# Kernel optimization log

Hardware: AMD Instinct MI355X
Metric: run time of the kernel (lower is better)

## Reference

```python
"""Hybrid streaming-encoder trunk: DEPTH layers, YOCO-style dual path.

Layers [0, DEPTH//2) use mixer A (chunk-causal gated linear attention, GLA);
layers [DEPTH//2, DEPTH) use mixer B (forgetting attention, FoX) reading ONE
shared K/V + forget-gate stream computed from the residual stream right after
the last A layer. Every layer is a macaron block:
  x += 1/2 SwiGLU(rmsnorm(x))
  x += W_out [main-mixer heads | 4 memory cross-attention heads](rmsnorm(x))
  x += 1/2 SwiGLU(rmsnorm(x))
Inputs : x (BATCH, SEQ, D_MODEL), mem (BATCH, 256, D_MODEL), weights.
Output : (BATCH, SEQ, D_MODEL).
"""
import jax, jax.numpy as jnp
from jax import lax
import numpy as np

D_MODEL = 2048
BATCH = 8
SEQ = 4096
DEPTH = 4

CHUNK = 64
Q_BLOCK = 128
HEAD_DIM = 128
MEM_TOKENS = 256
MEM_HEADS = 4
MEM_W = MEM_HEADS * HEAD_DIM
MIX_W = D_MODEL
MAIN_W = MIX_W - MEM_W
GLA_HEADS = 4
GLA_KEY = MAIN_W // 2
GLA_HK = GLA_KEY // GLA_HEADS
GLA_HV = MAIN_W // GLA_HEADS
GLA_GATE_RANK = 16
GLA_GATE_NORMALIZER = 16.0
FOX_HEADS = MAIN_W // HEAD_DIM
D_FF = 256 * ((8 * D_MODEL // 3 + 255) // 256)
A_IN = 2 * GLA_KEY + MAIN_W + GLA_GATE_RANK + MAIN_W + MEM_W
B_IN = 2 * MAIN_W + MEM_W
KV_SHARED = 2 * MAIN_W + FOX_HEADS
EPS = 1e-6


def _rmsnorm(x, g):
    xf = x.astype(jnp.float32)
    y = xf * lax.rsqrt(jnp.mean(xf * xf, axis=-1, keepdims=True) + EPS)
    return (y * g.astype(jnp.float32)).astype(x.dtype)


def _swiglu(h, w1, w3, w2):
    return (jax.nn.silu(h @ w1) * (h @ w3)) @ w2


def _gla_chunk_causal(q, k, v, log_a):
    """Chunk-causal GLA. q,k,log_a: (B,S,H,dk); v: (B,S,H,dv).
    State S_c = diag(prod_chunk a) S_{c-1} + sum_{s in c} (k_s * prod_{s<j<=end} a_j)^T v_s;
    every frame of chunk c reads o_t = q_t S_c (its whole chunk and all earlier ones)."""
    b, s, h, dk = q.shape
    dv = v.shape[-1]
    n = s // CHUNK

    def to_chunks(t):
        return jnp.moveaxis(t.reshape(b, n, CHUNK, h, t.shape[-1]), 1, 0)

    qc, kc, vc = to_chunks(q), to_chunks(k), to_chunks(v)
    cum = jnp.cumsum(to_chunks(log_a), axis=2)
    total = cum[:, :, -1:]
    k_dec = (kc.astype(jnp.float32) * jnp.exp(total - cum)).astype(k.dtype)
    a_chunk = jnp.exp(total[:, :, 0])

    def step(state, inp):
        q_c, k_c, v_c, a_c = inp
        state = a_c[..., None] * state + jnp.einsum(
            'bchk,bchv->bhkv', k_c, v_c, preferred_element_type=jnp.float32)
        out = jnp.einsum('bchk,bhkv->bchv', q_c.astype(jnp.float32), state)
        return state, out.astype(v_c.dtype)

    state0 = jnp.zeros((b, h, dk, dv), jnp.float32)
    _, o = lax.scan(step, state0, (qc, k_dec, vc, a_chunk))
    return jnp.moveaxis(o, 0, 1).reshape(b, s, h, dv)


def _forgetting_attention(q, k, v, cum_log_f):
    """FoX: softmax(q.k/sqrt(d) + c[t] - c[s]) over s <= t, c = cumsum log f.
    q,k,v: (B,S,H,D); cum_log_f: (B,H,S) float32. Swept in 128-query blocks,
    each block reads only the key prefix up to its last query."""
    b, s, h, d = q.shape
    scale = d ** -0.5
    outs = []
    for i in range(s // Q_BLOCK):
        q0 = i * Q_BLOCK
        q1 = q0 + Q_BLOCK
        logits = jnp.einsum('bqhd,bkhd->bhqk', q[:, q0:q1], k[:, :q1],
                            preferred_element_type=jnp.float32) * scale
        logits = logits + cum_log_f[:, :, q0:q1, None] - cum_log_f[:, :, None, :q1]
        causal = (q0 + jnp.arange(Q_BLOCK))[:, None] >= jnp.arange(q1)[None, :]
        p = jax.nn.softmax(jnp.where(causal, logits, -jnp.inf), axis=-1)
        outs.append(jnp.einsum('bhqk,bkhd->bqhd', p.astype(v.dtype), v[:, :q1]))
    return jnp.concatenate(outs, axis=1)


def _memory_attention(qm, mk, mv):
    """Cross-attention into memory tokens. qm: (B,S,Hm,D); mk,mv: (B,M,Hm,D)."""
    logits = jnp.einsum('bshd,bmhd->bhsm', qm, mk,
                        preferred_element_type=jnp.float32) * (qm.shape[-1] ** -0.5)
    p = jax.nn.softmax(logits, axis=-1)
    return jnp.einsum('bhsm,bmhd->bshd', p.astype(mv.dtype), mv)


def setup_inputs(seed: int = 0) -> dict:
    key = jax.random.key(seed)
    ks = jax.random.split(key, 32)
    f32 = jnp.float32
    n_a = DEPTH // 2
    n_b = DEPTH - n_a

    def w(k, shape, fan_in, scale=1.0):
        return jax.random.normal(k, shape, f32) * (scale * fan_in ** -0.5)

    def gain(k, shape):
        return 1.0 + 0.05 * jax.random.normal(k, shape, f32)

    return {
        "x": jax.random.normal(ks[0], (BATCH, SEQ, D_MODEL), f32),
        "mem": jax.random.normal(ks[1], (BATCH, MEM_TOKENS, D_MODEL), f32),
        "ffn_norm": gain(ks[2], (DEPTH, 2, D_MODEL)),
        "ffn_w1": w(ks[3], (DEPTH, 2, D_MODEL, D_FF), D_MODEL),
        "ffn_w3": w(ks[4], (DEPTH, 2, D_MODEL, D_FF), D_MODEL),
        "ffn_w2": w(ks[5], (DEPTH, 2, D_FF, D_MODEL), D_FF),
        "mix_norm": gain(ks[6], (DEPTH, D_MODEL)),
        "mem_norm": gain(ks[7], (DEPTH, D_MODEL)),
        "w_mem_kv": w(ks[8], (DEPTH, D_MODEL, 2 * MEM_W), D_MODEL),
        "mem_q_norm": gain(ks[9], (DEPTH, HEAD_DIM)),
        "mem_k_norm": gain(ks[10], (DEPTH, HEAD_DIM)),
        "w_out": w(ks[11], (DEPTH, MIX_W, D_MODEL), MIX_W),
        "a_w_in": w(ks[12], (n_a, D_MODEL, A_IN), D_MODEL),
        "a_w_gate_up": w(ks[13], (n_a, GLA_GATE_RANK, GLA_KEY), GLA_GATE_RANK),
        "a_b_gate": 0.1 * jax.random.normal(ks[14], (n_a, GLA_KEY), f32),
        "a_out_norm": gain(ks[15], (n_a, GLA_HV)),
        "b_w_in": w(ks[16], (n_b, D_MODEL, B_IN), D_MODEL),
        "b_q_norm": gain(ks[17], (n_b, HEAD_DIM)),
        "kv_norm": gain(ks[18], (D_MODEL,)),
        "w_kv": w(ks[19], (D_MODEL, KV_SHARED), D_MODEL),
        "b_f": jax.random.uniform(ks[20], (FOX_HEADS,), f32, 1.0, 5.0),
        "k_norm": gain(ks[21], (HEAD_DIM,)),
    }


def reference(x, mem, ffn_norm, ffn_w1, ffn_w3, ffn_w2, mix_norm, mem_norm,
              w_mem_kv, mem_q_norm, mem_k_norm, w_out, a_w_in, a_w_gate_up,
              a_b_gate, a_out_norm, b_w_in, b_q_norm, kv_norm, w_kv, b_f, k_norm):
    bsz, seq, _ = x.shape
    n_a = a_w_in.shape[0]
    a_split = list(np.cumsum([GLA_KEY, GLA_KEY, MAIN_W, GLA_GATE_RANK, MAIN_W]))
    b_split = [MAIN_W, 2 * MAIN_W]
    ks_shared = vs_shared = cum_shared = None

    for l in range(DEPTH):
        if l == n_a:
            hs = _rmsnorm(x, kv_norm)
            k_s, v_s, f_s = jnp.split(hs @ w_kv, b_split, axis=-1)
            ks_shared = _rmsnorm(k_s.reshape(bsz, seq, FOX_HEADS, HEAD_DIM), k_norm)
            vs_shared = v_s.reshape(bsz, seq, FOX_HEADS, HEAD_DIM)
            log_f = jax.nn.log_sigmoid((f_s + b_f).astype(jnp.float32))
            cum_shared = jnp.moveaxis(jnp.cumsum(log_f, axis=1), 1, 2)

        x = x + 0.5 * _swiglu(_rmsnorm(x, ffn_norm[l, 0]), ffn_w1[l, 0],
                              ffn_w3[l, 0], ffn_w2[l, 0])

        h = _rmsnorm(x, mix_norm[l])
        if l < n_a:
            q, k, v, lr, g, qm = jnp.split(h @ a_w_in[l], a_split, axis=-1)
            q = q.reshape(bsz, seq, GLA_HEADS, GLA_HK) * (GLA_HK ** -0.5)
            k = k.reshape(bsz, seq, GLA_HEADS, GLA_HK)
            v = v.reshape(bsz, seq, GLA_HEADS, GLA_HV)
            log_a = jax.nn.log_sigmoid(
                (lr @ a_w_gate_up[l] + a_b_gate[l]).astype(jnp.float32)) / GLA_GATE_NORMALIZER
            log_a = log_a.reshape(bsz, seq, GLA_HEADS, GLA_HK)
            o = _gla_chunk_causal(q, k, v, log_a)
            o = _rmsnorm(o, a_out_norm[l]) * jax.nn.silu(g.reshape(bsz, seq, GLA_HEADS, GLA_HV))
        else:
            j = l - n_a
            q, g, qm = jnp.split(h @ b_w_in[j], b_split, axis=-1)
            q = _rmsnorm(q.reshape(bsz, seq, FOX_HEADS, HEAD_DIM), b_q_norm[j])
            o = _forgetting_attention(q, ks_shared, vs_shared, cum_shared)
            o = o * jax.nn.sigmoid(g.reshape(bsz, seq, FOX_HEADS, HEAD_DIM))
        o = o.reshape(bsz, seq, MAIN_W)

        mh = _rmsnorm(mem, mem_norm[l])
        mkv = (mh @ w_mem_kv[l]).reshape(bsz, mem.shape[1], 2, MEM_HEADS, HEAD_DIM)
        mk = _rmsnorm(mkv[:, :, 0], mem_k_norm[l])
        mv = mkv[:, :, 1]
        qm = _rmsnorm(qm.reshape(bsz, seq, MEM_HEADS, HEAD_DIM), mem_q_norm[l])
        mo = _memory_attention(qm, mk, mv).reshape(bsz, seq, MEM_W)

        x = x + jnp.concatenate([o, mo], axis=-1) @ w_out[l]

        x = x + 0.5 * _swiglu(_rmsnorm(x, ffn_norm[l, 1]), ffn_w1[l, 1],
                              ffn_w3[l, 1], ffn_w2[l, 1])
    return x
```

## Files before the change

kernel.hip:

```cpp
#include <hip/hip_runtime.h>
#include <cstdio>
#include <cstdint>
__device__ __forceinline__ int lane_id_v() { int l; asm volatile("v_mbcnt_lo_u32_b32 %0, -1, 0\n\tv_mbcnt_hi_u32_b32 %0, -1, %0" : "=v"(l)); return l; }
namespace pg8 {
#define PG8_LAS __attribute__((address_space(3)))
typedef unsigned short bf16_t;
typedef short bf16x8 __attribute__((ext_vector_type(8)));
typedef float f32x4 __attribute__((ext_vector_type(4)));
typedef unsigned u32x4 __attribute__((ext_vector_type(4)));
constexpr int BM = 256, BK = 64, HALF = 128, HTB = HALF * BK * 2  , STAGE_BYTES = 8 * HTB, NXCD = 8, WGM = 8;

__host__ __device__ __forceinline__ int lds_byte(int r, int c) { const int st = (r >> 4) * 2 + (c >> 5), rr = r & 15, cc = c & 31, ob = rr * 64 + cc * 2; return st * 1024 + (ob ^ (((ob >> 9) & 1) << 5)); }
__host__ __device__ __forceinline__ void stage_rc(int b, int& R, int& C) { const int st = b / 1024, sb = b % 1024, swz = sb ^ (((sb >> 9) & 1) << 5); R = (st >> 1) * 16 + swz / 64; C = (st & 1) * 32 + (swz % 64) / 2; }
__host__ __device__ __forceinline__ int perm32(int rho) { const int n = rho >> 4, i = rho & 15; return 8 * (i >> 2) + 4 * n + (i & 3); }

struct Unit { int pm, pn; };
struct Gemm { const bf16_t* A; const bf16_t* Bt; int M, N, K; };

struct StaticOrder {
    int nM, nN, nwg, G, c;
    __host__ __device__ void init(int M, int N, int G_, int c_) { nM = M / BM; nN = N / BM; nwg = nM * nN; G = G_; c = c_; }
    __host__ __device__ bool next(int i, Unit& u) const {
        const long L = (long)i * G + c; if (L >= nwg) return false;
        int wgid = (int)L; { const int q = nwg / NXCD, r = nwg % NXCD, xcd = wgid % NXCD, off = wgid / NXCD; wgid = (xcd < r ? xcd * (q + 1) : r * (q + 1) + (xcd - r) * q) + off; }
        const int nig = WGM * nN, gid = wgid / nig, fm = gid * WGM, gsz = (nM - fm) < WGM ? (nM - fm) : WGM;
        u.pm = fm + ((wgid % nig) % gsz); u.pn = (wgid % nig) / gsz; return true;
    }
    __device__ __forceinline__ void a_ready(const Unit&) const {}
    __device__ __forceinline__ void done(const Unit&) const {}
};

__device__ __forceinline__ unsigned cvt_pk_bf16(float lo, float hi) { unsigned r; asm volatile("v_cvt_pk_bf16_f32 %0, %1, %2" : "=v"(r) : "v"(lo), "v"(hi)); return r; }
typedef float f32x2 __attribute__((ext_vector_type(2)));
__device__ __forceinline__ f32x2 gelu_pk(f32x2 v) {
    const f32x2 av = __builtin_elementwise_abs(v), d = av * 0.2316418882f + 1.0f;
    f32x2 t; t.x = __builtin_amdgcn_rcpf(d.x); t.y = __builtin_amdgcn_rcpf(d.y);
    f32x2 q = t * 0.5307027145f + (-0.7265760135f); q = q * t + 0.7107068705f; q = q * t + (-0.142248368f); q = q * t + 0.127414796f; q = q * t;
    const f32x2 s = (v * v) * (-0.72134752044f);
    f32x2 e; e.x = __builtin_amdgcn_exp2f(s.x); e.y = __builtin_amdgcn_exp2f(s.y);
    const f32x2 m = v * (q * e), r = v - m;
    f32x2 o; o.x = v.x < 0.f ? m.x : r.x; o.y = v.y < 0.f ? m.y : r.y; return o;
}

template <int ACT  > struct EpiBf16 {
    static constexpr bool PERM = true, AFTER_DRAIN = false; static_assert(ACT == 0 || ACT == 1, "EpiBf16: ACT is 0 (none) or 1 (gelu_pk)");
    bf16_t* O; int ldc; const float* bias; int split_cols; size_t split_stride; float scale0;
    __device__ __forceinline__ void operator()(const f32x4 (&acc)[2][2][4][2], const Unit& u, int wr, int wc, int fr, int fq) const {
        const int row0 = u.pm * BM + wr * 64 + fr; int colt = u.pn * BM; bf16_t* base = O;
        float sc = 1.f; if (split_cols) { const int t = colt / split_cols; base += (size_t)t * split_stride; colt -= t * split_cols; if (t == 0) sc = scale0; }
        const int col0 = colt + wc * 32 + 8 * fq, bcol0 = u.pn * BM + wc * 32 + 8 * fq;
        f32x4 bv[2][2];
#pragma unroll
        for (int bj = 0; bj < 2; ++bj)
#pragma unroll
            for (int n = 0; n < 2; ++n) bv[bj][n] = bias ? *(const f32x4*)(bias + bcol0 + bj * HALF + 4 * n) : (f32x4){0.f, 0.f, 0.f, 0.f};
#pragma unroll
        for (int ai = 0; ai < 2; ++ai)
#pragma unroll
            for (int m = 0; m < 4; ++m) { bf16_t* rowp = base + (size_t)(row0 + ai * HALF + m * 16) * ldc + col0;
#pragma unroll
                for (int bj = 0; bj < 2; ++bj) { f32x4 v0 = acc[ai][bj][m][0] + bv[bj][0], v1 = acc[ai][bj][m][1] + bv[bj][1];
                    if (ACT == 1) { f32x2 a = gelu_pk((f32x2){v0[0], v0[1]}), b = gelu_pk((f32x2){v0[2], v0[3]}), c = gelu_pk((f32x2){v1[0], v1[1]}), d = gelu_pk((f32x2){v1[2], v1[3]});
                        v0 = (f32x4){a.x, a.y, b.x, b.y}; v1 = (f32x4){c.x, c.y, d.x, d.y}; }
                    v0 = v0 * sc; v1 = v1 * sc; u32x4 w; w.x = cvt_pk_bf16(v0[0], v0[1]); w.y = cvt_pk_bf16(v0[2], v0[3]); w.z = cvt_pk_bf16(v1[0], v1[1]); w.w = cvt_pk_bf16(v1[2], v1[3]);
                    *(u32x4*)(rowp + bj * HALF) = w; } }
    }
};

__device__ __forceinline__ unsigned pkbf(float lo, float hi) {
    typedef __bf16 bf2_t __attribute__((ext_vector_type(2))); typedef float fl2_t __attribute__((ext_vector_type(2)));
    fl2_t v = {lo, hi}; bf2_t r = __builtin_convertvector(v, bf2_t); return __builtin_bit_cast(unsigned, r);
}
__device__ __forceinline__ float silu_f(float x) { return x * __builtin_amdgcn_rcpf(1.0f + __builtin_amdgcn_exp2f(-1.4426950408889634f * x)); }

struct EpiSwiGLU {
    static constexpr bool PERM = true, AFTER_DRAIN = false;
    bf16_t* O; int ldc;
    __device__ __forceinline__ void operator()(const f32x4 (&acc)[2][2][4][2], const Unit& u, int wr, int wc, int fr, int fq) const {
        const int row0 = u.pm * BM + wr * 64 + fr, col0 = u.pn * HALF + wc * 32 + 8 * fq;
#pragma unroll
        for (int ai = 0; ai < 2; ++ai)
#pragma unroll
            for (int m = 0; m < 4; ++m) { bf16_t* rowp = O + (size_t)(row0 + ai * HALF + m * 16) * ldc + col0;
                const f32x4 g0 = acc[ai][0][m][0], g1 = acc[ai][0][m][1], u0 = acc[ai][1][m][0], u1 = acc[ai][1][m][1];
                u32x4 w;
                w.x = pkbf(silu_f(g0[0]) * u0[0], silu_f(g0[1]) * u0[1]); w.y = pkbf(silu_f(g0[2]) * u0[2], silu_f(g0[3]) * u0[3]);
                w.z = pkbf(silu_f(g1[0]) * u1[0], silu_f(g1[1]) * u1[1]); w.w = pkbf(silu_f(g1[2]) * u1[2], silu_f(g1[3]) * u1[3]);
                *(u32x4*)rowp = w; }
    }
};
struct EpiResAdd {
    static constexpr bool PERM = false, AFTER_DRAIN = false;
    const float* base; float* out; int ldc; float scale;
    __device__ __forceinline__ void operator()(const f32x4 (&acc)[2][2][4][2], const Unit& u, int wr, int wc, int fr, int fq) const {
        const int row0 = u.pm * BM + wr * 64 + fr, col0 = u.pn * BM + wc * 32 + 4 * fq;
#pragma unroll
        for (int ai = 0; ai < 2; ++ai) {
            f32x4 b[4][2][2];
#pragma unroll
            for (int m = 0; m < 4; ++m) { const size_t off = (size_t)(row0 + ai * HALF + m * 16) * ldc + col0;
#pragma unroll
                for (int bj = 0; bj < 2; ++bj)
#pragma unroll
                    for (int n = 0; n < 2; ++n) b[m][bj][n] = *(const f32x4*)(base + off + bj * HALF + n * 16); }
#pragma unroll
            for (int m = 0; m < 4; ++m) { const size_t off = (size_t)(row0 + ai * HALF + m * 16) * ldc + col0;
#pragma unroll
                for (int bj = 0; bj < 2; ++bj)
#pragma unroll
                    for (int n = 0; n < 2; ++n) *(f32x4*)(out + off + bj * HALF + n * 16) = b[m][bj][n] + acc[ai][bj][m][n] * scale; }
            asm volatile("" ::: "memory"); }
    }
};
struct EpiF32 {
    static constexpr bool PERM = false, AFTER_DRAIN = false;
    float* C; int ldc;
    __device__ __forceinline__ void operator()(const f32x4 (&acc)[2][2][4][2], const Unit& u, int wr, int wc, int fr, int fq) const {
        const int row0 = u.pm * BM + wr * 64 + fr, col0 = u.pn * BM + wc * 32 + 4 * fq;
#pragma unroll
        for (int ai = 0; ai < 2; ++ai)
#pragma unroll
            for (int m = 0; m < 4; ++m) { float* rowp = C + (size_t)(row0 + ai * HALF + m * 16) * ldc + col0;
#pragma unroll
                for (int bj = 0; bj < 2; ++bj)
#pragma unroll
                    for (int n = 0; n < 2; ++n) *(f32x4*)(rowp + bj * HALF + n * 16) = acc[ai][bj][m][n]; }
    }
};
struct EpiB16 {
    static constexpr bool PERM = true, AFTER_DRAIN = false;
    bf16_t* O; int ldc;
    __device__ __forceinline__ void operator()(const f32x4 (&acc)[2][2][4][2], const Unit& u, int wr, int wc, int fr, int fq) const {
        const int row0 = u.pm * BM + wr * 64 + fr, col0 = u.pn * BM + wc * 32 + 8 * fq;
#pragma unroll
        for (int ai = 0; ai < 2; ++ai)
#pragma unroll
            for (int m = 0; m < 4; ++m) { bf16_t* rowp = O + (size_t)(row0 + ai * HALF + m * 16) * ldc + col0;
#pragma unroll
                for (int bj = 0; bj < 2; ++bj) { const f32x4 v0 = acc[ai][bj][m][0], v1 = acc[ai][bj][m][1];
                    u32x4 w; w.x = pkbf(v0[0], v0[1]); w.y = pkbf(v0[2], v0[3]); w.z = pkbf(v1[0], v1[1]); w.w = pkbf(v1[2], v1[3]);
                    *(u32x4*)(rowp + bj * HALF) = w; } }
    }
};
struct EpiKV {
    static constexpr bool PERM = true, AFTER_DRAIN = false;
    bf16_t* O; int ldc; float* F;
    __device__ __forceinline__ void operator()(const f32x4 (&acc)[2][2][4][2], const Unit& u, int wr, int wc, int fr, int fq) const {
        const int row0 = u.pm * BM + wr * 64 + fr;
        if (u.pn < 12) {
            const int col0 = u.pn * BM + wc * 32 + 8 * fq;
#pragma unroll
            for (int ai = 0; ai < 2; ++ai)
#pragma unroll
                for (int m = 0; m < 4; ++m) { bf16_t* rowp = O + (size_t)(row0 + ai * HALF + m * 16) * ldc + col0;
#pragma unroll
                    for (int bj = 0; bj < 2; ++bj) { const f32x4 v0 = acc[ai][bj][m][0], v1 = acc[ai][bj][m][1];
                        u32x4 w; w.x = pkbf(v0[0], v0[1]); w.y = pkbf(v0[2], v0[3]); w.z = pkbf(v1[0], v1[1]); w.w = pkbf(v1[2], v1[3]);
                        *(u32x4*)(rowp + bj * HALF) = w; } }
        } else if (wc == 0 && fq < 2) {
#pragma unroll
            for (int ai = 0; ai < 2; ++ai)
#pragma unroll
                for (int m = 0; m < 4; ++m) { float* rowp = F + (size_t)(row0 + ai * HALF + m * 16) * 16 + 8 * fq;
                    *(f32x4*)(rowp) = acc[ai][0][m][0]; *(f32x4*)(rowp + 4) = acc[ai][0][m][1]; }
        }
    }
};
template <class Epi, class Sched, bool ALIGN_EPI = false, bool SP2 = false>
__device__ __forceinline__ void gemm_phase(PG8_LAS unsigned char* lds, const Gemm g, const Sched& S, const Epi& E, const int wave_in) {
    const int tid_l = wave_in * 64 + lane_id_v();
    const int tid = tid_l, wid = wave_in, lane = tid & 63, wr = wid >> 2, wc = wid & 3, fr = lane & 15, fq = lane >> 4;
    const int K = g.K, nt = K / BK;
    unsigned voffA[2], voffB[2];
#pragma unroll
    for (int i = 0; i < 2; ++i) { int R, C; stage_rc(tid * 16 + i * 8192, R, C); const int Rb = Epi::PERM ? ((R & ~31) + perm32(R & 31)) : R;
        voffA[i] = (unsigned)(R * K + C) * 2u; voffB[i] = (unsigned)(Rb * K + C) * 2u; }
    const size_t kstep = (size_t)(BK * 2);
    const size_t hstep = (size_t)HALF * K * 2;
    const size_t tstep = 2 * hstep;
    const unsigned ldsw = (unsigned)wid * 1024u;
    const int aoff = lds_byte(wr * 64 + fr, fq * 8), boff = lds_byte(wc * 32 + fr, fq * 8);
#define PG8_SA(b, h) (((b) * 2 + (h)) * HTB)
#define PG8_SB(b, h) ((4 + (b) * 2 + (h)) * HTB)
#define PG8_STAGE(bufoff, gbase, voff) do { _Pragma("unroll") for (int _i = 0; _i < 2; ++_i) \
        __builtin_amdgcn_global_load_lds((const unsigned*)((const char*)(gbase) + (voff)[_i]), (PG8_LAS unsigned*)(lds + (bufoff) + ldsw + _i * 8192), 16, 0, 0); } while (0)
#define PG8_LDA(dst, b, h) do { _Pragma("unroll") for (int m = 0; m < 4; ++m) _Pragma("unroll") for (int k = 0; k < 2; ++k) dst[m][k] = *(const PG8_LAS bf16x8*)(lds + PG8_SA(b, h) + aoff + m * 2048 + k * 1024); } while (0)
#define PG8_LDB(dst, b, h) do { _Pragma("unroll") for (int n = 0; n < 2; ++n) _Pragma("unroll") for (int k = 0; k < 2; ++k) dst[n][k] = *(const PG8_LAS bf16x8*)(lds + PG8_SB(b, h) + boff + n * 2048 + k * 1024); } while (0)
#define PG8_MMA(ai, bj, At, Bt) do { __builtin_amdgcn_s_setprio(1); _Pragma("unroll") for (int m = 0; m < 4; ++m) _Pragma("unroll") for (int n = 0; n < 2; ++n) _Pragma("unroll") for (int k = 0; k < 2; ++k) \
        acc[ai][bj][m][n] = __builtin_amdgcn_mfma_f32_16x16x32_bf16(Bt[n][k], At[m][k], acc[ai][bj][m][n], 0, 0, 0); __builtin_amdgcn_s_setprio(0); } while (0)
#define PG8_WAIT_V(n) asm volatile("s_waitcnt vmcnt(" #n ")" ::: "memory")
#define PG8_WAIT_L(n) asm volatile("s_waitcnt lgkmcnt(" #n ")" ::: "memory")
#define PG8_BAR __builtin_amdgcn_s_barrier()
#define PG8_SCHED __builtin_amdgcn_sched_barrier(0)
    Unit cur, nxt; int ui = 0;
    if (!S.next(0, cur)) return;
    f32x4 acc[2][2][4][2];
#pragma unroll
    for (int a = 0; a < 2; ++a)
#pragma unroll
        for (int b = 0; b < 2; ++b)
#pragma unroll
            for (int m = 0; m < 4; ++m)
#pragma unroll
                for (int n = 0; n < 2; ++n) acc[a][b][m][n] = (f32x4){0.f, 0.f, 0.f, 0.f};
    bf16x8 At[4][2], B0[2][2], B1[2][2];
    const char* cA = (const char*)g.A + (size_t)cur.pm * tstep; const char* cB = (const char*)g.Bt + (size_t)cur.pn * tstep;
    S.a_ready(cur);
    if constexpr (SP2) {
        PG8_STAGE(PG8_SB(0, 0), cB, voffB); PG8_STAGE(PG8_SB(0, 1), cB + hstep, voffB); PG8_STAGE(PG8_SA(0, 0), cA, voffA); PG8_STAGE(PG8_SA(0, 1), cA + hstep, voffA);
        if (wr == 1) PG8_BAR;
        PG8_WAIT_V(2); PG8_BAR;
        PG8_STAGE(PG8_SB(1, 0), cB + kstep, voffB); PG8_STAGE(PG8_SA(1, 0), cA + kstep, voffA); PG8_STAGE(PG8_SB(1, 1), cB + hstep + kstep, voffB);
        PG8_WAIT_V(6); PG8_BAR;
    } else {
        PG8_STAGE(PG8_SB(0, 0), cB, voffB); PG8_STAGE(PG8_SA(0, 0), cA, voffA); PG8_STAGE(PG8_SB(0, 1), cB + hstep, voffB); PG8_STAGE(PG8_SA(0, 1), cA + hstep, voffA);
        if (wr == 1) PG8_BAR;
        PG8_WAIT_V(4); PG8_BAR;
        PG8_STAGE(PG8_SB(1, 0), cB + kstep, voffB); PG8_STAGE(PG8_SA(1, 0), cA + kstep, voffA); PG8_STAGE(PG8_SB(1, 1), cB + hstep + kstep, voffB);
        PG8_WAIT_V(6); PG8_BAR;
    }
    for (;;) {
        const bool has_next = S.next(ui + 1, nxt);
        const char* nA = has_next ? (const char*)g.A + (size_t)nxt.pm * tstep : cA; const char* nB = has_next ? (const char*)g.Bt + (size_t)nxt.pn * tstep : cB;
        for (int t = 0; t < nt; t += 2) {
            const bool last = (t == nt - 2);
            const char* a1 = cA + (size_t)(t + 1) * kstep;
            const char* a2 = last ? nA : cA + (size_t)(t + 2) * kstep; const char* b2 = last ? nB : cB + (size_t)(t + 2) * kstep;
            const char* a3 = a2 + kstep; const char* b3 = b2 + kstep;
            if (last && has_next) S.a_ready(nxt);
            if constexpr (SP2) {
            PG8_LDB(B0, 0, 0); PG8_LDB(B1, 0, 1); PG8_SCHED; PG8_LDA(At, 0, 0); PG8_STAGE(PG8_SA(1, 1), a1 + hstep, voffA);
            PG8_WAIT_V(8); PG8_WAIT_L(0); PG8_BAR; PG8_MMA(0, 0, At, B0); PG8_MMA(0, 1, At, B1); PG8_BAR; PG8_SCHED;
            PG8_LDA(At, 0, 1); PG8_STAGE(PG8_SB(0, 0), b2, voffB); PG8_STAGE(PG8_SB(0, 1), b2 + hstep, voffB); PG8_STAGE(PG8_SA(0, 0), a2, voffA);
            PG8_WAIT_V(8); PG8_WAIT_L(0); PG8_BAR; PG8_MMA(1, 0, At, B0); PG8_MMA(1, 1, At, B1); PG8_BAR; PG8_SCHED;
            PG8_LDB(B0, 1, 0); PG8_LDB(B1, 1, 1); PG8_SCHED; PG8_LDA(At, 1, 0); PG8_STAGE(PG8_SA(0, 1), a2 + hstep, voffA);
            PG8_WAIT_V(8); PG8_WAIT_L(0); PG8_BAR; PG8_MMA(0, 0, At, B0); PG8_MMA(0, 1, At, B1); PG8_BAR; PG8_SCHED;
            PG8_LDA(At, 1, 1); PG8_STAGE(PG8_SB(1, 0), b3, voffB); PG8_STAGE(PG8_SB(1, 1), b3 + hstep, voffB); PG8_STAGE(PG8_SA(1, 0), a3, voffA);
            PG8_WAIT_V(8); PG8_WAIT_L(0); PG8_BAR; PG8_MMA(1, 0, At, B0); PG8_MMA(1, 1, At, B1); PG8_BAR; PG8_SCHED;
            } else {
            PG8_LDB(B0, 0, 0); PG8_SCHED; PG8_LDA(At, 0, 0); PG8_STAGE(PG8_SA(1, 1), a1 + hstep, voffA);
            PG8_WAIT_L(8); PG8_BAR; PG8_WAIT_L(0); PG8_MMA(0, 0, At, B0); PG8_BAR; PG8_SCHED;
            PG8_LDB(B1, 0, 1); PG8_STAGE(PG8_SB(0, 0), b2, voffB);
            PG8_BAR; PG8_WAIT_L(0); PG8_MMA(0, 1, At, B1); PG8_BAR;
            PG8_LDA(At, 0, 1); PG8_STAGE(PG8_SA(0, 0), a2, voffA);
            PG8_BAR; PG8_WAIT_L(0); PG8_MMA(1, 0, At, B0); PG8_BAR; PG8_SCHED;
            PG8_STAGE(PG8_SB(0, 1), b2 + hstep, voffB);
            PG8_WAIT_V(6); PG8_BAR; PG8_MMA(1, 1, At, B1); PG8_BAR;
            PG8_LDB(B0, 1, 0); PG8_SCHED; PG8_LDA(At, 1, 0); PG8_STAGE(PG8_SA(0, 1), a2 + hstep, voffA);
            PG8_WAIT_L(8); PG8_BAR; PG8_WAIT_L(0); PG8_MMA(0, 0, At, B0); PG8_BAR; PG8_SCHED;
            PG8_LDB(B1, 1, 1); PG8_STAGE(PG8_SB(1, 0), b3, voffB);
            PG8_BAR; PG8_WAIT_L(0); PG8_MMA(0, 1, At, B1); PG8_BAR;
            PG8_LDA(At, 1, 1); PG8_STAGE(PG8_SA(1, 0), a3, voffA);
            PG8_BAR; PG8_WAIT_L(0); PG8_MMA(1, 0, At, B0); PG8_BAR; PG8_SCHED;
            PG8_STAGE(PG8_SB(1, 1), b3 + hstep, voffB);
            PG8_WAIT_V(6); PG8_BAR; PG8_MMA(1, 1, At, B1); PG8_BAR;
            }
        }
        if constexpr (ALIGN_EPI) { if (wr == 0) PG8_BAR; }
        if constexpr (!Epi::AFTER_DRAIN) { E(acc, cur, wr, wc, fr, fq); S.done(cur); }
        if (!has_next) break;
#pragma unroll
        for (int a = 0; a < 2; ++a)
#pragma unroll
            for (int b = 0; b < 2; ++b)
#pragma unroll
                for (int m = 0; m < 4; ++m)
#pragma unroll
                    for (int n = 0; n < 2; ++n) acc[a][b][m][n] = (f32x4){0.f, 0.f, 0.f, 0.f};
        cur = nxt; cA = nA; cB = nB; ++ui;
        if constexpr (ALIGN_EPI) { if (wr == 1) PG8_BAR; }
    }
    PG8_WAIT_V(0);
    if constexpr (!ALIGN_EPI) { if (wr == 0) PG8_BAR; }
    PG8_BAR;
    if constexpr (Epi::AFTER_DRAIN) { E.fused(acc, cur, wr, wc, fr, fq, lds, wid, lane); S.done(cur); }
#undef PG8_SA
#undef PG8_SB
#undef PG8_STAGE
#undef PG8_LDA
#undef PG8_LDB
#undef PG8_MMA
#undef PG8_WAIT_V
#undef PG8_WAIT_L
#undef PG8_BAR
#undef PG8_SCHED
}
}

namespace fa {
constexpr float SCALE = 0.08838834764831845f;
constexpr int D = 128, NW = 8, QBLK = 32, KVBLK = 64, QB = NW * QBLK;
constexpr int SHM_V = KVBLK * D * 2, SHM_K = KVBLK * D * 2;
constexpr int LDS_BYTES = 2 * SHM_V + 2 * SHM_K + NW * 64 * 4;
constexpr float THR = 8.f;
constexpr int OP = 2048;
typedef unsigned short bf16;
typedef short bf16x8 __attribute__((ext_vector_type(8)));
typedef short s16x4 __attribute__((ext_vector_type(4)));
typedef float f32x16 __attribute__((ext_vector_type(16)));
typedef float f32x4 __attribute__((ext_vector_type(4)));
typedef unsigned u32x4 __attribute__((ext_vector_type(4)));

#define KSWZ(row, colB) ((row) * 256 + ((colB) ^ (((row) & 7) << 4)))
#define SBAR() __builtin_amdgcn_sched_barrier(0)
__device__ __forceinline__ int v_st(int k, int c) { const int kk = (k & ~0xC) | ((k & 4) << 1) | ((k & 8) >> 1); return ((kk >> 3) * 4 + (c >> 5)) * 512 + ((kk & 7) * 32 + (c & 31)) * 2; }
__device__ __forceinline__ int v_rd_base(int lane) { return ((lane & 3) << 3) | (((lane >> 2) & 3) << 6) | (((lane >> 4) & 1) << 5) | (((lane >> 5) & 1) << 8); }
constexpr int v_rd_off(int d0, int ks, int half) { return d0 * 512 + ks * 4096 + half * 2048; }
__device__ __forceinline__ int crow(int r, int hi) { return (r & 3) + 8 * (r >> 2) + 4 * hi; }
__device__ __forceinline__ unsigned cvtpk(float lo, float hi) {
    unsigned r; asm volatile("v_cvt_pk_bf16_f32 %0, %1, %2" : "=v"(r) : "v"(lo), "v"(hi)); return r;
}
__device__ __forceinline__ bf16x8 load8(const bf16* p) { return *reinterpret_cast<const bf16x8*>(p); }
__device__ __forceinline__ bf16x8 cb_frag(float c, int hi) {
    const unsigned u1 = __float_as_uint(c) & 0xffff0000u; const float r1 = c - __uint_as_float(u1);
    const unsigned v1 = __float_as_uint(r1) & 0xffff0000u; const float r2 = r1 - __uint_as_float(v1);
    const unsigned w1 = __float_as_uint(r2) & 0xffff0000u;
    u32x4 w = {hi ? 0u : ((u1 >> 16) | v1), hi ? 0u : (w1 >> 16), 0u, 0u};
    return *reinterpret_cast<bf16x8*>(&w);
}
__device__ __forceinline__ int hi_opaque() { return lane_id_v() >> 5; }
__device__ __forceinline__ bf16x8 ones_frag(int hi) { u32x4 w = {hi ? 0u : 0x3F803F80u, hi ? 0u : 0x00003F80u, 0u, 0u}; return *reinterpret_cast<bf16x8*>(&w); }
__device__ __forceinline__ void mask_tile(f32x16& p0, f32x16& p1, int dq, unsigned W) {
    const float NEG = -__builtin_inff();
#pragma unroll
    for (int r = 0; r < 16; ++r) {
        const int c = (r & 3) + 8 * (r >> 2);
        if ((unsigned)(dq - c) >= W) p0[r] = NEG;
        if ((unsigned)(dq - c - 32) >= W) p1[r] = NEG;
    }
}
__device__ __forceinline__ void partialSM(f32x16& p0, f32x16& p1, float& m_reg, float& mn, float& alpha) {
    float pmax = p0[0]; for (int r = 1; r < 16; ++r) pmax = fmaxf(pmax, p0[r]); for (int r = 0; r < 16; ++r) pmax = fmaxf(pmax, p1[r]);
    { auto rr = __builtin_amdgcn_permlane32_swap(__float_as_uint(pmax), __float_as_uint(pmax), false, false);
      pmax = fmaxf(__uint_as_float(rr[0]), __uint_as_float(rr[1])); }
    constexpr float C2 = 1.4426950408889634f * SCALE;
    if (__builtin_expect(__all((pmax - m_reg) * SCALE <= THR), 1)) { mn = m_reg; alpha = 1.f; }
    else { mn = fmaxf(m_reg, pmax); alpha = __builtin_amdgcn_exp2f((m_reg - mn) * C2); m_reg = mn; }
    const float mnL = -mn * C2;
    for (int r = 0; r < 16; ++r) p0[r] = fmaf(p0[r], C2, mnL); for (int r = 0; r < 16; ++r) p1[r] = fmaf(p1[r], C2, mnL);
    for (int r = 0; r < 16; ++r) p0[r] = __builtin_amdgcn_exp2f(p0[r]);
}
__device__ __forceinline__ void finishSM(f32x16& p0, f32x16& p1, float alpha, float& l_reg, bf16x8& pa0, bf16x8& pa1, bf16x8& pa2, bf16x8& pa3) {
    for (int r = 0; r < 16; ++r) p1[r] = __builtin_amdgcn_exp2f(p1[r]);
    float ps = 0; for (int r = 0; r < 16; ++r) ps += p0[r]; for (int r = 0; r < 16; ++r) ps += p1[r];
    { auto rr = __builtin_amdgcn_permlane32_swap(__float_as_uint(ps), __float_as_uint(ps), false, false);
      ps = __uint_as_float(rr[0]) + __uint_as_float(rr[1]); }
    l_reg = l_reg * alpha + ps;
#define PK4(P, B_, OUT) do { unsigned a0 = cvtpk(P[B_+0], P[B_+1]), a1 = cvtpk(P[B_+2], P[B_+3]);                          \
        unsigned b0 = cvtpk(P[B_+4], P[B_+5]), b1 = cvtpk(P[B_+6], P[B_+7]);                                             \
        auto r0 = __builtin_amdgcn_permlane32_swap(a0, b0, false, false); auto r1 = __builtin_amdgcn_permlane32_swap(a1, b1, false, false); \
        u32x4 w = {r0[0], r1[0], r0[1], r1[1]}; OUT = *reinterpret_cast<bf16x8*>(&w); } while (0)
    PK4(p0, 0, pa0); PK4(p0, 8, pa1); PK4(p1, 0, pa2); PK4(p1, 8, pa3);
#undef PK4
}
template <int KB>
__device__ __forceinline__ void qkt(f32x16& p0, f32x16& p1, const char* K_lds, int r32, int hi, const bf16x8* qr, bf16x8 kx0, bf16x8 kx1, bf16x8 qx) {
    p0 = __builtin_amdgcn_mfma_f32_32x32x16_bf16(kx0, qx, f32x16{}, 0, 0, 0);
    p1 = __builtin_amdgcn_mfma_f32_32x32x16_bf16(kx1, qx, f32x16{}, 0, 0, 0);
    const char* kb[4];
#pragma unroll
    for (int dd = 0; dd < 4; ++dd) kb[dd] = K_lds + KB * SHM_K + KSWZ(r32, (dd * 16 + hi * 8) * 2);
#pragma unroll
    for (int d0 = 0; d0 < 8; ++d0) { const char* a = kb[d0 & 3] + (d0 >> 2) * 128;
        bf16x8 b0 = *reinterpret_cast<const bf16x8*>(a);
        bf16x8 b1 = *reinterpret_cast<const bf16x8*>(a + 32 * 256);
        p0 = __builtin_amdgcn_mfma_f32_32x32x16_bf16(b0, qr[d0], p0, 0, 0, 0);
        p1 = __builtin_amdgcn_mfma_f32_32x32x16_bf16(b1, qr[d0], p1, 0, 0, 0); }
}
template <int VB>
__device__ __forceinline__ void pv_tile(f32x16* o, int vb0, bf16x8 pa0, bf16x8 pa1, bf16x8 pa2, bf16x8 pa3) {
#define TRRD(dst, off) asm volatile("ds_read_b64_tr_b16 %0, %1 offset:%2" : "=&v"(dst) : "v"(vb0), "i"(off) : "memory")
#define PV_D0(d0) do { s16x4 l0, l1, l2, l3, h0, h1, h2, h3; constexpr int b_ = VB * SHM_V + v_rd_off(d0, 0, 0);     \
        TRRD(l0, b_); TRRD(h0, b_ + 2048); TRRD(l1, b_ + 4096); TRRD(h1, b_ + 6144); TRRD(l2, b_ + 8192); TRRD(h2, b_ + 10240); TRRD(l3, b_ + 12288); TRRD(h3, b_ + 14336); \
        asm volatile("s_waitcnt lgkmcnt(0)" ::: "memory"); SBAR();                 \
        o[d0] = __builtin_amdgcn_mfma_f32_32x32x16_bf16(pa0, (bf16x8){l0[0], l0[1], l0[2], l0[3], h0[0], h0[1], h0[2], h0[3]}, o[d0], 0, 0, 0);   \
        o[d0] = __builtin_amdgcn_mfma_f32_32x32x16_bf16(pa1, (bf16x8){l1[0], l1[1], l1[2], l1[3], h1[0], h1[1], h1[2], h1[3]}, o[d0], 0, 0, 0);   \
        o[d0] = __builtin_amdgcn_mfma_f32_32x32x16_bf16(pa2, (bf16x8){l2[0], l2[1], l2[2], l2[3], h2[0], h2[1], h2[2], h2[3]}, o[d0], 0, 0, 0);   \
        o[d0] = __builtin_amdgcn_mfma_f32_32x32x16_bf16(pa3, (bf16x8){l3[0], l3[1], l3[2], l3[3], h3[0], h3[1], h3[2], h3[3]}, o[d0], 0, 0, 0); } while (0)
    PV_D0(0); PV_D0(1); PV_D0(2); PV_D0(3);
#undef PV_D0
#undef TRRD
}

struct BlockRef { const bf16* Q; const bf16* K; const bf16* V; bf16* O; const bf16* G; const float* CB; int P0, skv, qp, kp; };
struct Seam { bf16x8 qr[8]; bf16x8 st_v0, st_v1, st_k0, st_k1; float cb0, cb1; };
#define ROWP(p, k0, rr, pitch) ((p) + (size_t)(k0) * (pitch) + (unsigned)((rr) * (pitch) + sc))
#define VMW() asm volatile("s_waitcnt vmcnt(0)" ::: "memory")
#define VMWN(n) asm volatile("s_waitcnt vmcnt(%0)" :: "i"(n) : "memory")
#define SLOAD_H(Kp, Vp, Cp, k0, pitch) do { S.st_v0 = load8(ROWP(Vp, k0, sr, pitch)); S.st_v1 = load8(ROWP(Vp, k0, 32 + sr, pitch));              \
                         S.st_k0 = load8(ROWP(Kp, k0, sr, pitch)); S.st_k1 = load8(ROWP(Kp, k0, 32 + sr, pitch));                                    \
                         S.cb0 = (Cp) ? (Cp)[(k0) + r32] : 0.f; S.cb1 = (Cp) ? (Cp)[(k0) + 32 + r32] : 0.f; } while (0)
#define SWRITE_HK(bf) do { *(bf16x8*)(K_lds + (bf) * SHM_K + kws) = S.st_k0; *(bf16x8*)(K_lds + (bf) * SHM_K + kws + 32 * 256) = S.st_k1; } while (0)
#define SWRITE_HV(bf) do { *(bf16x8*)(V_lds + (bf) * SHM_V + vst0) = S.st_v0; *(bf16x8*)(V_lds + (bf) * SHM_V + vst1) = S.st_v1; } while (0)
#define SWRITE_H(bf) do { SWRITE_HV(bf); SWRITE_HK(bf); } while (0)
__device__ __forceinline__ void attn_prime(const BlockRef& cur, char* lds, Seam& S, const int wave_in) {
    const int tid = wave_in * 64 + lane_id_v(), wid = wave_in, lane = tid & 63, r32 = lane & 31, hi = lane >> 5;
    const int sr = tid >> 4, sc = (tid & 15) * 8, kws = KSWZ(sr, sc * 2); char* K_lds = lds + 2 * SHM_V;
#pragma unroll
    for (int d0 = 0; d0 < 8; ++d0) S.qr[d0] = load8(cur.Q + (size_t)(wid * QBLK + r32) * cur.qp + d0 * 16 + hi * 8);
    SLOAD_H(cur.K, cur.V, cur.CB, 0, cur.kp); VMW(); SWRITE_HK(0);
    __syncthreads();
}
__device__ __forceinline__ void attn_block(const BlockRef& cur, const BlockRef& nxt, char* lds, Seam& S, const int wave_in) {
    const int tid = wave_in * 64 + lane_id_v(), wid = wave_in, lane = tid & 63, r32 = lane & 31, hi = lane >> 5;
    constexpr int W = 1 << 30;
    int j_hi = (cur.P0 + QB - 1) / KVBLK + 1; if (j_hi > cur.skv / KVBLK) j_hi = cur.skv / KVBLK;
    const int NT = j_hi;
    const int qlo = cur.P0 + wid * QBLK, qm = qlo + r32 - 4 * hi;
    char* V_lds = lds; char* K_lds = lds + 2 * SHM_V;
    float* ws = (float*)(lds + 2 * SHM_V + 2 * SHM_K) + wid * 64; float* li_l = ws, * al_l = ws + 32;
    float m_reg = -1e30f, l_reg = 0; f32x16 o[4] = {};
    const int sr = tid >> 4, sc = (tid & 15) * 8, vst0 = v_st(sr, sc), vst1 = v_st(32 + sr, sc), kws = KSWZ(sr, sc * 2);
    const int vb0 = (int)(uintptr_t)V_lds + v_rd_base(lane);
    const bf16* Kh = cur.K; const bf16* Vh = cur.V; const float* Ch = cur.CB; const int KP = cur.kp;
#define QX() ones_frag(hi_opaque())
#define RESC(a) do { if (__any((a) < 1.f)) { if (hi == 0) al_l[r32] = (a); asm volatile("s_waitcnt lgkmcnt(0)" ::: "memory");              \
                     for (int d_ = 0; d_ < 4; ++d_) for (int r = 0; r < 16; ++r) o[d_][r] *= al_l[crow(r, hi)]; } } while (0)
#define KBASE(t) ((t) * KVBLK)
#define MASKT(P0_, P1_, t) do { const int kb_ = KBASE(t); if (kb_ + KVBLK - 1 > qlo) mask_tile(P0_, P1_, qm - kb_, (unsigned)W); } while (0)
#define SEAM_K0() do { VMWN(8); SWRITE_HK(0); SBAR(); } while (0)
    f32x16 pA0, pA1, pB0, pB1; float mnA, mnB, alA, alB; bf16x8 pa0, pa1, pa2, pa3; bf16x8 kx0, kx1;
    SWRITE_HV(0); SBAR();
    kx0 = cb_frag(S.cb0, hi); kx1 = cb_frag(S.cb1, hi);
    if (NT > 1) SLOAD_H(Kh, Vh, Ch, KBASE(1), KP);
    SBAR(); qkt<0>(pA0, pA1, K_lds, r32, hi, S.qr, kx0, kx1, QX());
    MASKT(pA0, pA1, 0); partialSM(pA0, pA1, m_reg, mnA, alA);
    if (NT > 1) { VMW(); SWRITE_H(1); }
    __syncthreads();
#define HALF_STEP(PX0, PX1, mnX, alX, PY0, PY1, alY, t, KB, VB, SB) do {                                                      \
        SBAR(); kx0 = cb_frag(S.cb0, hi); kx1 = cb_frag(S.cb1, hi);                                                           \
        qkt<KB>(PX0, PX1, K_lds, r32, hi, S.qr, kx0, kx1, QX());                                                                \
        finishSM(PY0, PY1, alY, l_reg, pa0, pa1, pa2, pa3); SBAR();                                                           \
        if ((t) + 1 < NT) { SLOAD_H(Kh, Vh, Ch, KBASE((t) + 1), KP); SBAR(); }                                                \
        pv_tile<VB>(o, vb0, pa0, pa1, pa2, pa3); MASKT(PX0, PX1, (t)); partialSM(PX0, PX1, m_reg, mnX, alX);                  \
        __syncthreads();                                                                                                      \
        if ((t) + 1 < NT) { VMW(); SWRITE_H(SB); }                                                                            \
        RESC(alX); __syncthreads(); } while (0)
    for (int t = 1; t + 1 < NT; t += 2) {
        HALF_STEP(pB0, pB1, mnB, alB, pA0, pA1, alA, t, 1, 0, 0);
        HALF_STEP(pA0, pA1, mnA, alA, pB0, pB1, alB, t + 1, 0, 1, 1);
    }
    const bool even = (NT & 1) == 0;
    if (even) { SBAR(); kx0 = cb_frag(S.cb0, hi); kx1 = cb_frag(S.cb1, hi); qkt<1>(pB0, pB1, K_lds, r32, hi, S.qr, kx0, kx1, QX()); SBAR(); }
    SLOAD_H(nxt.K, nxt.V, nxt.CB, 0, nxt.kp); SBAR();
#pragma unroll
    for (int d0 = 0; d0 < 8; ++d0) S.qr[d0] = load8(nxt.Q + (size_t)(wid * QBLK + r32) * nxt.qp + d0 * 16 + hi * 8);
    SBAR();
    finishSM(pA0, pA1, alA, l_reg, pa0, pa1, pa2, pa3); SBAR();
    pv_tile<0>(o, vb0, pa0, pa1, pa2, pa3);
    if (even) { MASKT(pB0, pB1, NT - 1); partialSM(pB0, pB1, m_reg, mnB, alB); __syncthreads(); RESC(alB);
        finishSM(pB0, pB1, alB, l_reg, pa0, pa1, pa2, pa3); SBAR(); pv_tile<1>(o, vb0, pa0, pa1, pa2, pa3); }
    SBAR(); SEAM_K0();
    if (hi == 0) li_l[r32] = l_reg; asm volatile("s_waitcnt lgkmcnt(0)" ::: "memory");
    float rli[16];
#pragma unroll
    for (int r = 0; r < 16; ++r) rli[r] = __builtin_amdgcn_rcpf(li_l[crow(r, hi)]);
    bf16* Ow = cur.O + (size_t)(wid * QBLK) * OP;
    const bf16* Gw = cur.G ? cur.G + (size_t)(wid * QBLK) * cur.qp : nullptr; const int GP = cur.qp;
#pragma unroll
    for (int r = 0; r < 16; ++r) { const int orow = crow(r, hi);
#pragma unroll
        for (int d0 = 0; d0 < 4; ++d0) { float v = o[d0][r] * rli[r];
            if (Gw) { const float g = __uint_as_float(((unsigned)Gw[(size_t)orow * GP + d0 * 32 + r32]) << 16);
                      v *= __builtin_amdgcn_rcpf(1.0f + __builtin_amdgcn_exp2f(-1.4426950408889634f * g)); }
            const float vn = __uint_as_float((unsigned)__builtin_amdgcn_update_dpp(0, (int)__float_as_uint(v), 0xB1, 0xF, 0xF, true));
            if ((r32 & 1) == 0) *(unsigned*)(Ow + (size_t)orow * OP + d0 * 32 + r32) = cvtpk(v, vn); } }
    __syncthreads();
#undef QX
#undef RESC
#undef KBASE
#undef MASKT
#undef SEAM_K0
#undef HALF_STEP
}
#undef ROWP
#undef VMW
#undef VMWN
#undef SLOAD_H
#undef SWRITE_HK
#undef SWRITE_HV
#undef SWRITE_H
#undef KSWZ
#undef SBAR
}

constexpr int NWAVES = 8;
#ifndef MK_PER_PHASE
#define MK_PER_PHASE 0
#endif
#ifndef MK_STOP_PC
#define MK_STOP_PC 1000
#endif
constexpr int NPH = 50;

constexpr int BATCH = 8, SEQ = 4096, DM = 2048, M = BATCH * SEQ, FF = 5632, NUP = 2 * FF, DEPTH = 4;
constexpr int NA = 5888, NB = 3584, NKV = 3328, NMEMW = 4096;
constexpr int A_Q = 0, A_K = 768, A_V = 1536, A_G = 3072, A_QM = 4608, A_GATE = 5120;
constexpr int B_Q = 0, B_G = 1536, B_QM = 3072;
constexpr int MEMT = 256, MROWS = BATCH * MEMT;
constexpr float EPS = 1e-6f;

constexpr size_t MiB = 1u << 20;
constexpr size_t WS_CTL = 0, CTL_ZERO_BYTES = 1 * MiB;
constexpr size_t WS_CB = 1 * MiB, WS_F = 3 * MiB, WS_ACH = 5 * MiB, WS_MEMB = 8 * MiB, WS_MKVF = 16 * MiB, WS_MK = 48 * MiB, WS_MV = 56 * MiB;
constexpr size_t WS_WUP = 64 * MiB, WS_WDN = 416 * MiB, WS_WAIN = 592 * MiB, WS_WBIN = 638 * MiB, WS_WOUT = 666 * MiB, WS_WKV = 698 * MiB, WS_WMEM = 711 * MiB;
constexpr size_t WS_HMIX = 728 * MiB, WS_ACT = 856 * MiB, WS_KDT = 1224 * MiB, WS_VT = 1272 * MiB, WS_OG = 1368 * MiB, WS_KSVS = 1224 * MiB, WS_END = 1464 * MiB;
static_assert(WS_WUP + 8 * (size_t)NUP * DM * 2 <= WS_WDN && WS_WDN + 8 * (size_t)DM * FF * 2 <= WS_WAIN && WS_WAIN + 2 * (size_t)NA * DM * 2 <= WS_WBIN && WS_WBIN + 2 * (size_t)NB * DM * 2 <= WS_WOUT &&
              WS_WOUT + 4 * (size_t)DM * DM * 2 <= WS_WKV && WS_WKV + (size_t)NKV * DM * 2 <= WS_WMEM && WS_WMEM + (size_t)NMEMW * DM * 2 <= WS_HMIX && WS_HMIX + (size_t)M * DM * 2 <= WS_ACT &&
              WS_ACT + (size_t)M * NA * 2 <= WS_KDT && WS_KDT + (size_t)2048 * 192 * 64 * 2 <= WS_VT && WS_VT + (size_t)2048 * 384 * 64 * 2 <= WS_OG && WS_OG + (size_t)M * 1536 * 2 <= WS_END &&
              WS_KSVS + (size_t)M * 3072 * 2 <= WS_END && WS_MKVF + (size_t)MROWS * NMEMW * 4 <= WS_MK && WS_MEMB + (size_t)MROWS * DM * 2 <= WS_MKVF, "d_ws map");
constexpr int CW_TMO = 0, CW_BAR = 4096;
constexpr int RING_BYTES = 131072, LDSCTL_OFF = RING_BYTES, MISC_OFF = LDSCTL_OFF + 320, LDS_BYTES = 147456;

#define GAS __attribute__((address_space(1)))
#define LAS __attribute__((address_space(3)))
typedef unsigned short bf16;
typedef unsigned v4u __attribute__((ext_vector_type(4)));
typedef float f32x4 __attribute__((ext_vector_type(4)));
typedef float f32x16 __attribute__((ext_vector_type(16)));
typedef short bf16x8 __attribute__((ext_vector_type(8)));
typedef GAS unsigned gu32;
#define RLX_AGENT __ATOMIC_RELAXED, __HIP_MEMORY_SCOPE_AGENT
#define LDS_WAIT() asm volatile("s_waitcnt lgkmcnt(0)" ::: "memory")
using pg8::pkbf;
__device__ __forceinline__ float bf_lo(unsigned w) { return __uint_as_float(w << 16); }
__device__ __forceinline__ float bf_hi(unsigned w) { return __uint_as_float(w & 0xffff0000u); }
__device__ __forceinline__ float bf2f(bf16 b) { return __uint_as_float(((unsigned)b) << 16); }
__device__ __forceinline__ float logsig(float x) { return fminf(x, 0.f) - __logf(1.0f + __expf(-fabsf(x))); }
#define XCH1(v)  __uint_as_float((unsigned)__builtin_amdgcn_update_dpp(0, (int)__float_as_uint(v), 0xB1, 0xF, 0xF, true))
#define XCH2(v)  __uint_as_float((unsigned)__builtin_amdgcn_update_dpp(0, (int)__float_as_uint(v), 0x4E, 0xF, 0xF, true))
#define XCH4(v)  __uint_as_float((unsigned)__builtin_amdgcn_ds_swizzle((int)__float_as_uint(v), (4 << 10) | 0x1f))
#define XCH8(v)  __uint_as_float((unsigned)__builtin_amdgcn_ds_swizzle((int)__float_as_uint(v), (8 << 10) | 0x1f))
#define XCH16(v) __uint_as_float((unsigned)__builtin_amdgcn_ds_swizzle((int)__float_as_uint(v), (16 << 10) | 0x1f))
__device__ __forceinline__ float wave_sum(float v) {
    v += XCH1(v); v += XCH2(v); v += XCH4(v); v += XCH8(v); v += XCH16(v);
    const auto rr = __builtin_amdgcn_permlane32_swap(__float_as_uint(v), __float_as_uint(v), false, false);
    return __uint_as_float(rr[0]) + __uint_as_float(rr[1]);
}
__device__ __forceinline__ int launder_s(int v) { asm volatile("" : "+s"(v)); return v; }

#define XB_TMO      128
#define XB_XCNT(j)  (256  + 64 * (j))
#define XB_XSUB(j)  (1280 + 64 * (j))
#define XB_XGEN(j)  (2304 + 64 * (j))
#define XB_TOP      3328
#define XB_TOPGEN   3392
#define XCD_BAR_WORDS 3456
#define XB_SPIN_CAP (1u << 18)
__device__ __forceinline__ unsigned xb_ld(unsigned* p)              { return __hip_atomic_load(p, __ATOMIC_RELAXED, __HIP_MEMORY_SCOPE_AGENT); }
__device__ __forceinline__ unsigned xb_add(unsigned* p, unsigned v) { return __hip_atomic_fetch_add(p, v, __ATOMIC_RELAXED, __HIP_MEMORY_SCOPE_AGENT); }
__device__ __forceinline__ unsigned xb_xcc_id() { return (unsigned)__builtin_amdgcn_s_getreg((3 << 11) | 20) & 0xFu; }
#define XB_SPIN(cond, bar) do { unsigned _sp = 0; while (cond) { __builtin_amdgcn_s_sleep(1); \
    if ((++_sp & 255u) == 0u) { if (xb_ld(&(bar)[XB_TMO])) break; if (_sp > XB_SPIN_CAP) { atomicAdd(&(bar)[XB_TMO], 1u); break; } } } } while (0)
struct XcdBarrier { unsigned* bar; unsigned x; volatile LAS unsigned* st; int wave; };
__device__ __forceinline__ XcdBarrier xcd_barrier_post(unsigned* bar, volatile LAS unsigned* st, int wave) {
    XcdBarrier b; b.bar = bar; b.x = xb_xcc_id(); b.st = st; b.wave = wave;
    if (threadIdx.x == 0) (void)xb_add(&bar[XB_XCNT(b.x)], 1u);
    return b;
}
__device__ __forceinline__ void xcd_barrier_complete(unsigned* bar, unsigned x, unsigned& nloc, unsigned& nx) {
    const unsigned G = gridDim.x * gridDim.y * gridDim.z;
    unsigned sum, cnt, mine, sp = 0u;
    for (;;) {
        sum = 0u; cnt = 0u; mine = 0u;
#pragma unroll
        for (unsigned j = 0; j < 16; ++j) { const unsigned c = xb_ld(&bar[XB_XCNT(j)]); sum += c; cnt += (c > 0u) ? 1u : 0u; mine = (j == x) ? c : mine; }
        if (sum == G) break;
        __builtin_amdgcn_s_sleep(1);
        if ((++sp & 255u) == 0u) { if (xb_ld(&bar[XB_TMO])) break; if (sp > XB_SPIN_CAP) { atomicAdd(&bar[XB_TMO], 1u); break; } }
    }
    nloc = mine > 0u ? mine : 1u; nx = cnt > 0u ? cnt : 1u;
}
__device__ __forceinline__ void xcd_barrier(const XcdBarrier& b) {
    asm volatile("s_waitcnt vmcnt(0)" ::: "memory");
    __syncthreads();
    if (b.wave == 0 && lane_id_v() == 0) {
        unsigned* bar = b.bar;
        __builtin_amdgcn_s_waitcnt(0);
        unsigned nloc = b.st[0], nx = b.st[1];
        if (nloc == 0u) { xcd_barrier_complete(bar, b.x, nloc, nx); b.st[0] = nloc; b.st[1] = nx; }
        const unsigned old = xb_add(&bar[XB_XSUB(b.x)], 1u);
        const unsigned gen = old / nloc;
        if (old + 1u == (gen + 1u) * nloc) {
            __builtin_amdgcn_fence(__ATOMIC_RELEASE, "agent");
            asm volatile("s_waitcnt vmcnt(0)" ::: "memory");
            const unsigned og = xb_add(&bar[XB_TOP], 1u);
            const unsigned tg = og / nx;
            if (og + 1u == (tg + 1u) * nx) xb_add(&bar[XB_TOPGEN], 1u);
            else XB_SPIN(xb_ld(&bar[XB_TOPGEN]) == tg, bar);
            __builtin_amdgcn_fence(__ATOMIC_ACQUIRE, "agent");
            xb_add(&bar[XB_XGEN(b.x)], 1u);
            asm volatile("s_waitcnt vmcnt(0)" ::: "memory");
        } else {
            XB_SPIN(xb_ld(&bar[XB_XGEN(b.x)]) == gen, bar);
            __builtin_amdgcn_fence(__ATOMIC_ACQUIRE, "agent");
            asm volatile("s_waitcnt vmcnt(0)" ::: "memory");
        }
    }
    __syncthreads();
}

__device__ __forceinline__ const float* ldp(volatile LAS unsigned* T, int k) { const unsigned lo = __builtin_amdgcn_readfirstlane(T[2 * k]), hi = __builtin_amdgcn_readfirstlane(T[2 * k + 1]); return (const float*)(const GAS float*)(((unsigned long long)hi << 32) | lo); }
__device__ __forceinline__ int launder(int v) { asm volatile("" : "+v"(v)); return v; }
__device__ __forceinline__ int lane_id() { return lane_id_v(); }
__device__ __forceinline__ void cvt_item(const float* W, int ldw, int srccol, const float* gain, float scale, bf16* Bt, int K, int dstrow, int k0, LAS float* scr, int lane) {
#pragma unroll 8
    for (int i = 0; i < 32; ++i) { const int kk = 2 * i + (lane >> 5); const float g = gain ? gain[k0 + kk] * scale : scale;
        scr[kk * 33 + (lane & 31)] = W[(size_t)(k0 + kk) * ldw + srccol + (lane & 31)] * g; }
    LDS_WAIT();
    const int c = lane & 7;
#pragma unroll
    for (int j = 0; j < 4; ++j) { const int n = (lane >> 3) + 8 * j; const LAS float* s = scr + (8 * c) * 33 + n;
        v4u o; o.x = pkbf(s[0 * 33], s[1 * 33]); o.y = pkbf(s[2 * 33], s[3 * 33]); o.z = pkbf(s[4 * 33], s[5 * 33]); o.w = pkbf(s[6 * 33], s[7 * 33]);
        *(v4u*)(Bt + (size_t)(dstrow + n) * K + k0 + 8 * c) = o; }
    LDS_WAIT();
}
__device__ __forceinline__ void rms_row_to_bf16(const float* xrow, bf16* orow, int lane) {
    const f32x4* xr = (const f32x4*)xrow + lane;
    f32x4 v[8]; float s = 0.f;
#pragma unroll
    for (int j = 0; j < 8; ++j) { v[j] = xr[64 * j]; s += (v[j].x * v[j].x + v[j].y * v[j].y) + (v[j].z * v[j].z + v[j].w * v[j].w); }
    const float rinv = 1.0f / sqrtf(wave_sum(s) * (1.0f / DM) + EPS);
    unsigned long long* o8 = (unsigned long long*)orow + lane;
#pragma unroll
    for (int j = 0; j < 8; ++j) o8[64 * j] = (unsigned long long)pkbf(v[j].x * rinv, v[j].y * rinv) | ((unsigned long long)pkbf(v[j].z * rinv, v[j].w * rinv) << 32);
}
struct InPtrs { const float *x, *mem, *ffn_norm, *w1, *w3, *w2, *mix_norm, *mem_norm, *w_mem_kv, *mem_q_norm, *mem_k_norm, *w_out, *a_w_in, *a_w_gate_up, *a_b_gate, *a_out_norm, *b_w_in, *b_q_norm, *kv_norm, *w_kv, *b_f, *k_norm; };

__device__ __forceinline__ void convert_phase(volatile LAS unsigned* PT, unsigned char* ws, LAS unsigned char* lds, int gw, int NGW, int lane, int wave) {
    InPtrs I;
    I.x = ldp(PT, 0); I.mem = ldp(PT, 1); I.ffn_norm = ldp(PT, 2); I.w1 = ldp(PT, 3); I.w3 = ldp(PT, 4); I.w2 = ldp(PT, 5); I.mix_norm = ldp(PT, 6); I.mem_norm = ldp(PT, 7);
    I.w_mem_kv = ldp(PT, 8); I.mem_q_norm = ldp(PT, 9); I.mem_k_norm = ldp(PT, 10); I.w_out = ldp(PT, 11); I.a_w_in = ldp(PT, 12); I.a_w_gate_up = ldp(PT, 13); I.a_b_gate = ldp(PT, 14);
    I.a_out_norm = ldp(PT, 15); I.b_w_in = ldp(PT, 16); I.b_q_norm = ldp(PT, 17); I.kv_norm = ldp(PT, 18); I.w_kv = ldp(PT, 19); I.b_f = ldp(PT, 20); I.k_norm = ldp(PT, 21);
    LAS float* scr = (LAS float*)(lds + wave * 16384);
    bf16* WUP = (bf16*)(ws + WS_WUP); bf16* WDN = (bf16*)(ws + WS_WDN); bf16* WAIN = (bf16*)(ws + WS_WAIN); bf16* WBIN = (bf16*)(ws + WS_WBIN);
    bf16* WOUT = (bf16*)(ws + WS_WOUT); bf16* WKV = (bf16*)(ws + WS_WKV); bf16* WMEM = (bf16*)(ws + WS_WMEM);
    constexpr int IT_W1 = 8 * 32 * 176, IT_W2 = 8 * 88 * 64, IT_A = 2 * 32 * 160, IT_B = 2 * 32 * 112, IT_O = 4 * 32 * 64, IT_KV = 32 * 96, IT_MEM = 4 * 32 * 32;
    constexpr int IT_TOTAL = 2 * IT_W1 + IT_W2 + IT_A + IT_B + IT_O + IT_KV + IT_MEM;
    for (int it = gw; it < IT_TOTAL; it += NGW) {
        int r = it;
        if (r < 2 * IT_W1) { const int which = r / IT_W1; r -= which * IT_W1; const int mat = r / (32 * 176); r -= mat * (32 * 176); const int kb = r / 176, nb = r % 176; const int j0 = 32 * nb;
            cvt_item((which ? I.w3 : I.w1) + (size_t)mat * DM * FF, FF, j0, I.ffn_norm + mat * DM, 1.f, WUP + (size_t)mat * NUP * DM, DM, 256 * (j0 / 128) + which * 128 + (j0 % 128), 64 * kb, scr, lane); continue; }
        r -= 2 * IT_W1;
        if (r < IT_W2) { const int mat = r / (88 * 64); r -= mat * (88 * 64); const int kb = r / 64, nb = r % 64;
            cvt_item(I.w2 + (size_t)mat * FF * DM, DM, 32 * nb, nullptr, 1.f, WDN + (size_t)mat * DM * FF, FF, 32 * nb, 64 * kb, scr, lane); continue; }
        r -= IT_W2;
        if (r < IT_A) { const int l = r / (32 * 160); r -= l * (32 * 160); const int kb = r / 160, nb = r % 160; const int n0 = 32 * nb;
            cvt_item(I.a_w_in + (size_t)l * DM * 5136, 5136, n0 < 3072 ? n0 : n0 + 16, I.mix_norm + l * DM, n0 < 768 ? 0.07216878364870322f : 1.f, WAIN + (size_t)l * NA * DM, DM, n0, 64 * kb, scr, lane); continue; }
        r -= IT_A;
        if (r < IT_B) { const int j = r / (32 * 112); r -= j * (32 * 112); const int kb = r / 112, nb = r % 112;
            cvt_item(I.b_w_in + (size_t)j * DM * NB, NB, 32 * nb, I.mix_norm + (2 + j) * DM, 1.f, WBIN + (size_t)j * NB * DM, DM, 32 * nb, 64 * kb, scr, lane); continue; }
        r -= IT_B;
        if (r < IT_O) { const int l = r / (32 * 64); r -= l * (32 * 64); const int kb = r / 64, nb = r % 64;
            cvt_item(I.w_out + (size_t)l * DM * DM, DM, 32 * nb, nullptr, 1.f, WOUT + (size_t)l * DM * DM, DM, 32 * nb, 64 * kb, scr, lane); continue; }
        r -= IT_O;
        if (r < IT_KV) { const int kb = r / 96, nb = r % 96;
            cvt_item(I.w_kv, 3084, 32 * nb, I.kv_norm, 1.f, WKV, DM, 32 * nb, 64 * kb, scr, lane); continue; }
        r -= IT_KV;
        { const int l = r / (32 * 32); r -= l * (32 * 32); const int kb = r / 32, nb = r % 32;
            cvt_item(I.w_mem_kv + (size_t)l * DM * 1024, 1024, 32 * nb, I.mem_norm + l * DM, 1.f, WMEM, DM, l * 1024 + 32 * nb, 64 * kb, scr, lane); }
    }
    const int gtid = gw * 64 + lane, NT = NGW * 64;
    for (int idx = gtid; idx < 2 * 768 * 256; idx += NT) { const int l = idx / (768 * 256); const int rem = idx - l * (768 * 256); const int n = rem >> 8, k0 = (rem & 255) * 8;
        float a[8];
#pragma unroll
        for (int j = 0; j < 8; ++j) a[j] = 0.f;
        const float* win = I.a_w_in + (size_t)l * DM * 5136 + (size_t)k0 * 5136 + 3072; const float* wg = I.a_w_gate_up + (size_t)l * 16 * 768 + n;
#pragma unroll
        for (int rr = 0; rr < 16; ++rr) { const float g = wg[rr * 768];
#pragma unroll
            for (int j = 0; j < 8; ++j) a[j] += win[(size_t)j * 5136 + rr] * g; }
        const float* gn = I.mix_norm + l * DM + k0;
        v4u o; o.x = pkbf(a[0] * gn[0], a[1] * gn[1]); o.y = pkbf(a[2] * gn[2], a[3] * gn[3]); o.z = pkbf(a[4] * gn[4], a[5] * gn[5]); o.w = pkbf(a[6] * gn[6], a[7] * gn[7]);
        *(v4u*)(WAIN + (size_t)l * NA * DM + (size_t)(A_GATE + n) * DM + k0) = o; }
    for (int idx = gtid; idx < 256 * 256; idx += NT) { const int n = idx >> 8, k0 = (idx & 255) * 8;
        float a[8];
#pragma unroll
        for (int j = 0; j < 8; ++j) a[j] = (n < 12) ? I.w_kv[(size_t)(k0 + j) * 3084 + 3072 + n] * I.kv_norm[k0 + j] : 0.f;
        v4u o; o.x = pkbf(a[0], a[1]); o.y = pkbf(a[2], a[3]); o.z = pkbf(a[4], a[5]); o.w = pkbf(a[6], a[7]);
        *(v4u*)(WKV + (size_t)(3072 + n) * DM + k0) = o; }
    for (int m = gw; m < MROWS; m += NGW) rms_row_to_bf16(I.mem + (size_t)m * DM, (bf16*)(ws + WS_MEMB) + (size_t)m * DM, lane);
}
__device__ __forceinline__ void hn_pass(bf16* buf, int pitch, int col0, int nheads, const float* gain, int gw, int NGW, int lane) {
    const int l16 = lane & 15; const int ntask4 = M * nheads / 4;
    f32x4 g0 = *(const f32x4*)(gain + 8 * l16), g1 = *(const f32x4*)(gain + 8 * l16 + 4);
    for (int t4 = gw; t4 < ntask4; t4 += NGW) { const int t = t4 * 4 + (lane >> 4); const int row = t / nheads, hh = t - row * nheads;
        bf16* p = buf + (size_t)row * pitch + col0 + hh * 128 + 8 * l16;
        const v4u w = *(const v4u*)p;
        float x[8] = {bf_lo(w.x), bf_hi(w.x), bf_lo(w.y), bf_hi(w.y), bf_lo(w.z), bf_hi(w.z), bf_lo(w.w), bf_hi(w.w)};
        float ss = 0.f;
#pragma unroll
        for (int e = 0; e < 8; ++e) ss += x[e] * x[e];
        ss += XCH1(ss); ss += XCH2(ss); ss += XCH4(ss); ss += XCH8(ss);
        const float rinv = 1.0f / sqrtf(ss * (1.0f / 128.f) + EPS);
        v4u o; o.x = pkbf(x[0] * rinv * g0[0], x[1] * rinv * g0[1]); o.y = pkbf(x[2] * rinv * g0[2], x[3] * rinv * g0[3]);
        o.z = pkbf(x[4] * rinv * g1[0], x[5] * rinv * g1[1]); o.w = pkbf(x[6] * rinv * g1[2], x[7] * rinv * g1[3]);
        *(v4u*)p = o; }
}
__device__ __forceinline__ void mkmv_pass(const float* MKVF, bf16* MK, bf16* MV, const float* mem_k_norm, int gw, int NGW, int lane) {
    const int l16 = lane & 15;
    for (int t4 = gw; t4 < MROWS * 32 / 4; t4 += NGW) { const int t = t4 * 4 + (lane >> 4); const int row = t >> 5, rem = t & 31; const int l = rem >> 3, kv = (rem >> 2) & 1, hh = rem & 3;
        const float* src = MKVF + (size_t)row * NMEMW + l * 1024 + kv * 512 + hh * 128 + 8 * l16;
        const f32x4 a = *(const f32x4*)src, b = *(const f32x4*)(src + 4);
        float ss = (a.x * a.x + a.y * a.y) + (a.z * a.z + a.w * a.w) + (b.x * b.x + b.y * b.y) + (b.z * b.z + b.w * b.w);
        ss += XCH1(ss); ss += XCH2(ss); ss += XCH4(ss); ss += XCH8(ss);
        const float rinv = kv ? 1.0f : 1.0f / sqrtf(ss * (1.0f / 128.f) + EPS);
        f32x4 g0 = {1.f, 1.f, 1.f, 1.f}, g1 = {1.f, 1.f, 1.f, 1.f};
        if (!kv) { g0 = *(const f32x4*)(mem_k_norm + l * 128 + 8 * l16); g1 = *(const f32x4*)(mem_k_norm + l * 128 + 8 * l16 + 4); }
        v4u o; o.x = pkbf(a.x * rinv * g0[0], a.y * rinv * g0[1]); o.y = pkbf(a.z * rinv * g0[2], a.w * rinv * g0[3]);
        o.z = pkbf(b.x * rinv * g1[0], b.y * rinv * g1[1]); o.w = pkbf(b.z * rinv * g1[2], b.w * rinv * g1[3]);
        *(v4u*)((kv ? MV : MK) + ((size_t)l * MROWS + row) * 512 + hh * 128 + 8 * l16) = o; }
}
__device__ __forceinline__ void gla_prep(const bf16* PROJ, const float* b_gate  , bf16* KDT, bf16* VT, float* ACH, int gw, int NGW, int lane) {
    for (int t = gw; t < 2048; t += NGW) {
        const int b = t >> 8, c = (t >> 2) & 63, h = t & 3; const int ci = (b * 4 + h) * 64 + c;
        const bf16* P = PROJ + ((size_t)b * SEQ + c * 64) * NA;
        for (int cg = 0; cg < 3; ++cg) { const int d = cg * 64 + lane;
            const float bias = b_gate[h * 192 + d];
            const bf16* pg = P + A_GATE + h * 192 + d; const bf16* pk = P + A_K + h * 192 + d;
            float cum[64]; float run = 0.f;
#pragma unroll
            for (int j = 0; j < 64; ++j) { const float gp = bf2f(pg[(size_t)j * NA]) + bias; run += logsig(gp) * (1.0f / 16.0f); cum[j] = run; }
            ACH[ci * 192 + d] = __expf(run);
            bf16* dst = KDT + ((size_t)ci * 192 + d) * 64;
#pragma unroll
            for (int j8 = 0; j8 < 8; ++j8) { float kd[8];
#pragma unroll
                for (int e = 0; e < 8; ++e) { const int j = 8 * j8 + e; kd[e] = bf2f(pk[(size_t)j * NA]) * __expf(run - cum[j]); }
                v4u o; o.x = pkbf(kd[0], kd[1]); o.y = pkbf(kd[2], kd[3]); o.z = pkbf(kd[4], kd[5]); o.w = pkbf(kd[6], kd[7]);
                *(v4u*)(dst + 8 * j8) = o; } }
        for (int cg = 0; cg < 6; ++cg) { const int dv = cg * 64 + lane; const bf16* pv = P + A_V + h * 384 + dv; bf16* dst = VT + ((size_t)ci * 384 + dv) * 64;
#pragma unroll
            for (int j8 = 0; j8 < 8; ++j8) { unsigned r[8];
#pragma unroll
                for (int e = 0; e < 8; ++e) r[e] = pv[(size_t)(8 * j8 + e) * NA];
                v4u o; o.x = r[0] | (r[1] << 16); o.y = r[2] | (r[3] << 16); o.z = r[4] | (r[5] << 16); o.w = r[6] | (r[7] << 16);
                *(v4u*)(dst + 8 * j8) = o; } }
    }
}
__device__ __forceinline__ void gla_scan(const bf16* PROJ, const bf16* KDT, const bf16* VT, const float* ACH, bf16* OG, int vcu, int G, int wave, int lane) {
    const int r = lane & 31, hi = lane >> 5;
    for (int u = wave * G + vcu; u < 384; u += NWAVES * G) {
        const int bh = u / 12, n32 = u - bh * 12, b = bh >> 2, h = bh & 3;
        f32x16 S[6];
#pragma unroll
        for (int mt = 0; mt < 6; ++mt)
#pragma unroll
            for (int i = 0; i < 16; ++i) S[mt][i] = 0.f;
        for (int c = 0; c < 64; ++c) { const int ci = bh * 64 + c; const size_t t0 = (size_t)b * SEQ + c * 64;
            const bf16* kd = KDT + (size_t)ci * 192 * 64; const bf16* vt = VT + ((size_t)ci * 384 + n32 * 32) * 64; const float* ac = ACH + ci * 192;
            bf16x8 vb[4];
#pragma unroll
            for (int s = 0; s < 4; ++s) vb[s] = *(const bf16x8*)(vt + (size_t)r * 64 + 16 * s + 8 * hi);
#pragma unroll
            for (int mt = 0; mt < 6; ++mt) {
#pragma unroll
                for (int i4 = 0; i4 < 4; ++i4) { const f32x4 a4 = *(const f32x4*)(ac + 32 * mt + 8 * i4 + 4 * hi);
#pragma unroll
                    for (int e = 0; e < 4; ++e) S[mt][4 * i4 + e] *= a4[e]; }
#pragma unroll
                for (int s = 0; s < 4; ++s) { const bf16x8 ka = *(const bf16x8*)(kd + (size_t)(32 * mt + r) * 64 + 16 * s + 8 * hi);
                    S[mt] = __builtin_amdgcn_mfma_f32_32x32x16_bf16(ka, vb[s], S[mt], 0, 0, 0); } }
            f32x16 o0, o1;
#pragma unroll
            for (int i = 0; i < 16; ++i) { o0[i] = 0.f; o1[i] = 0.f; }
            const bf16* q0 = PROJ + (t0 + r) * NA + A_Q + h * 192; const bf16* q1 = q0 + (size_t)32 * NA;
#pragma unroll
            for (int mt = 0; mt < 6; ++mt)
#pragma unroll
                for (int s = 0; s < 2; ++s) {
                    v4u xw; xw.x = pkbf(S[mt][8 * s + 0], S[mt][8 * s + 1]); xw.y = pkbf(S[mt][8 * s + 2], S[mt][8 * s + 3]); xw.z = pkbf(S[mt][8 * s + 4], S[mt][8 * s + 5]); xw.w = pkbf(S[mt][8 * s + 6], S[mt][8 * s + 7]);
                    const bf16x8 xs = __builtin_bit_cast(bf16x8, xw);
                    const int dk0 = 32 * mt + 16 * s + 4 * hi;
                    const uint2 a0 = *(const uint2*)(q0 + dk0), a1 = *(const uint2*)(q0 + dk0 + 8), c0 = *(const uint2*)(q1 + dk0), c1 = *(const uint2*)(q1 + dk0 + 8);
                    v4u qa = {a0.x, a0.y, a1.x, a1.y}, qc = {c0.x, c0.y, c1.x, c1.y};
                    o0 = __builtin_amdgcn_mfma_f32_32x32x16_bf16(__builtin_bit_cast(bf16x8, qa), xs, o0, 0, 0, 0);
                    o1 = __builtin_amdgcn_mfma_f32_32x32x16_bf16(__builtin_bit_cast(bf16x8, qc), xs, o1, 0, 0, 0); }
            bf16* og = OG + t0 * 1536 + h * 384 + n32 * 32 + r;
#pragma unroll
            for (int i = 0; i < 16; ++i) { const int row = (i & 3) + 8 * (i >> 2) + 4 * hi;
                const float v0 = o0[i], v1 = o1[i]; const float n0 = XCH1(v0), n1 = XCH1(v1);
                if ((r & 1) == 0) { *(unsigned*)(og + (size_t)row * 1536) = pkbf(v0, n0); *(unsigned*)(og + (size_t)(32 + row) * 1536) = pkbf(v1, n1); } }
        }
    }
}
__device__ __forceinline__ void gla_post(const bf16* OG, const bf16* PROJ, const float* onorm  , bf16* MIX, int gw, int NGW, int lane) {
    const int la = lane < 48 ? lane : 0;
    const f32x4 g0 = *(const f32x4*)(onorm + 8 * la), g1 = *(const f32x4*)(onorm + 8 * la + 4);
    for (int t = gw; t < M * 4; t += NGW) { const int row = t >> 2, h = t & 3;
        v4u w = {0u, 0u, 0u, 0u}, gw4 = {0u, 0u, 0u, 0u};
        if (lane < 48) { w = *(const v4u*)(OG + (size_t)row * 1536 + h * 384 + 8 * lane); gw4 = *(const v4u*)(PROJ + (size_t)row * NA + A_G + h * 384 + 8 * lane); }
        float x[8] = {bf_lo(w.x), bf_hi(w.x), bf_lo(w.y), bf_hi(w.y), bf_lo(w.z), bf_hi(w.z), bf_lo(w.w), bf_hi(w.w)};
        float g[8] = {bf_lo(gw4.x), bf_hi(gw4.x), bf_lo(gw4.y), bf_hi(gw4.y), bf_lo(gw4.z), bf_hi(gw4.z), bf_lo(gw4.w), bf_hi(gw4.w)};
        float ss = 0.f;
#pragma unroll
        for (int e = 0; e < 8; ++e) ss += x[e] * x[e];
        const float rinv = 1.0f / sqrtf(wave_sum(ss) * (1.0f / 384.f) + EPS);
        float y[8];
#pragma unroll
        for (int e = 0; e < 8; ++e) y[e] = x[e] * rinv * (e < 4 ? g0[e] : g1[e - 4]) * pg8::silu_f(g[e]);
        if (lane < 48) { v4u o; o.x = pkbf(y[0], y[1]); o.y = pkbf(y[2], y[3]); o.z = pkbf(y[4], y[5]); o.w = pkbf(y[6], y[7]);
            *(v4u*)(MIX + (size_t)row * DM + h * 384 + 8 * lane) = o; } }
}
__device__ __forceinline__ void fox_cumsum(const float* F, const float* b_f, float* CB, int gw, int NGW, int lane) {
    for (int t = gw; t < BATCH * 12; t += NGW) { const int b = t / 12, h = t - b * 12; const float bf = b_f[h];
        const float* src = F + ((size_t)b * SEQ + lane * 64) * 16 + h;
        float v[64]; float run = 0.f;
#pragma unroll
        for (int j = 0; j < 64; ++j) { run += logsig(src[(size_t)j * 16] + bf); v[j] = run; }
        float incl = run;
#pragma unroll
        for (int o = 1; o < 64; o <<= 1) { const float y = __uint_as_float((unsigned)__builtin_amdgcn_ds_bpermute((lane - o) << 2, (int)__float_as_uint(incl))); if (lane >= o) incl += y; }
        const float excl = incl - run;
        float* dst = CB + (size_t)t * SEQ + lane * 64;
#pragma unroll
        for (int j = 0; j < 64; ++j) dst[j] = -(excl + v[j]) * 11.313708498984761f; }
}
struct AttCfg { const bf16* PROJ; const bf16* KSVS; const float* CB; const bf16* MK; const bf16* MV; bf16* MIX; int np, qmcol, fox, vcu, G; };
__device__ __forceinline__ fa::BlockRef att_ref(const AttCfg& c, int idx, int nf) {
    fa::BlockRef r;
    if (idx < nf) { const int L = c.vcu + c.G * (idx >> 1); const int bh = L >> 3, x = L & 7; const int qb = (idx & 1) ? 15 - x : x; const int b = bh / 12, h = bh - b * 12;
        const size_t row0 = (size_t)b * SEQ + qb * 256;
        r.Q = c.PROJ + row0 * c.np + B_Q + h * 128; r.G = c.PROJ + row0 * c.np + B_G + h * 128; r.K = c.KSVS + (size_t)b * SEQ * 3072 + h * 128; r.V = r.K + 1536; r.O = c.MIX + row0 * DM + h * 128;
        r.CB = c.CB + (size_t)bh * SEQ; r.P0 = qb * 256; r.skv = SEQ; r.qp = c.np; r.kp = 3072; }
    else { const int mb = c.vcu + c.G * (idx - nf); const int rb = mb >> 2, mh = mb & 3; const int b = rb >> 4; const size_t row0 = (size_t)rb * 256;
        r.Q = c.PROJ + row0 * c.np + c.qmcol + mh * 128; r.G = nullptr; r.K = c.MK + (size_t)b * MEMT * 512 + mh * 128; r.V = c.MV + (size_t)b * MEMT * 512 + mh * 128; r.O = c.MIX + row0 * DM + 1536 + mh * 128;
        r.CB = nullptr; r.P0 = 256; r.skv = MEMT; r.qp = c.np; r.kp = 512; }
    return r;
}
__device__ __forceinline__ void att_phase(const AttCfg& c, char* lds, int wave) {
    const int nfi = (c.fox && c.vcu < 768) ? (768 - c.vcu + c.G - 1) / c.G : 0, nf = 2 * nfi;
    const int nm = c.vcu < 512 ? (512 - c.vcu + c.G - 1) / c.G : 0;
    const int nblk = nf + nm;
    if (nblk == 0) return;
    fa::BlockRef cur = att_ref(c, 0, nf); fa::Seam S;
    fa::attn_prime(cur, lds, S, wave);
    for (int i = 0; i < nblk; ++i) {
        const fa::BlockRef nxt = (i + 1 < nblk) ? att_ref(c, i + 1, nf) : cur;
        fa::attn_block(cur, nxt, lds, S, wave);
        cur = nxt;
    }
}

struct Args { const float* in[22]; float* out; unsigned char* ws; int lo, hi; };
constexpr int PT_OUT = 22, PT_WS = 23;
#define PTR(k) ldp(PT, (k))
__global__ void __launch_bounds__(NWAVES * 64, 2) mega_fwd(Args args) {
    extern __shared__ __attribute__((aligned(16))) unsigned char lds_raw[];
    LAS unsigned char* lds = (LAS unsigned char*)lds_raw;
    volatile LAS unsigned* MISC = (volatile LAS unsigned*)(lds + MISC_OFF);
    volatile LAS unsigned* PT = (volatile LAS unsigned*)(lds + MISC_OFF + 128);
    const int wave = __builtin_amdgcn_readfirstlane((int)threadIdx.x >> 6);
    const int G = gridDim.x; const int bx = blockIdx.x; const int vcu = (G % 8 == 0) ? (bx % 8) * (G / 8) + bx / 8 : bx;
    const int gw = vcu * NWAVES + wave, NGW = G * NWAVES;
    for (int u = threadIdx.x; u < (LDS_BYTES - LDSCTL_OFF) / 4; u += NWAVES * 64) ((LAS unsigned*)(lds + LDSCTL_OFF))[u] = 0u;
    __syncthreads();
    if (threadIdx.x == 0) {
#pragma unroll
        for (int k = 0; k < 22; ++k) { const unsigned long long p = (unsigned long long)args.in[k]; PT[2 * k] = (unsigned)p; PT[2 * k + 1] = (unsigned)(p >> 32); }
        { const unsigned long long p = (unsigned long long)args.out; PT[2 * PT_OUT] = (unsigned)p; PT[2 * PT_OUT + 1] = (unsigned)(p >> 32); }
        { const unsigned long long p = (unsigned long long)args.ws; PT[2 * PT_WS] = (unsigned)p; PT[2 * PT_WS + 1] = (unsigned)(p >> 32); }
    }
    __syncthreads();
    const int lo = args.lo, hi = args.hi < MK_STOP_PC ? args.hi : MK_STOP_PC;
    const bool use_bar = (args.hi - args.lo) > 1;
    XcdBarrier bar; bar.bar = (unsigned*)((unsigned char*)PTR(PT_WS) + WS_CTL) + CW_BAR; bar.x = 0; bar.st = MISC + 8; bar.wave = wave;
    if (use_bar) bar = xcd_barrier_post(bar.bar, MISC + 8, wave);

    int pc = 0;
#define PH_ON (pc >= lo && pc < hi)
#define PH_END do { if (use_bar && pc >= lo && pc + 1 < hi) { XcdBarrier bb; bb.bar = (unsigned*)((unsigned char*)PTR(PT_WS) + WS_CTL) + CW_BAR; bb.x = bar.x; bb.st = MISC + 8; bb.wave = wave; xcd_barrier(bb); } ++pc; } while (0)
#define WSP ((unsigned char*)PTR(PT_WS))
#define PH_BEGIN if (PH_ON) { const int lane = lane_id(); const int gwp = launder_s(gw), vcup = launder_s(vcu), bxp = launder_s(bx), wavep = launder_s(wave); unsigned char* ws = WSP; (void)lane; (void)gwp; (void)vcup; (void)bxp; (void)wavep;
#define XOUT ((float*)PTR(PT_OUT))

    PH_BEGIN
#ifndef DBG_NO_CVT
        convert_phase(PT, ws, lds, gwp, NGW, lane, wavep);
#endif
    }
    PH_END;
    PH_BEGIN pg8::Gemm g{(const bf16*)(ws + WS_MEMB), (const bf16*)(ws + WS_WMEM), MROWS, NMEMW, DM}; pg8::StaticOrder S; S.init(MROWS, NMEMW, G, bxp);
        pg8::EpiF32 E{(float*)(ws + WS_MKVF), NMEMW};
        pg8::gemm_phase<pg8::EpiF32, pg8::StaticOrder, true, true>(lds, g, S, E, wavep); }
    PH_END;

    for (int l = 0; l < DEPTH; ++l) {
        for (int sub = 0; sub < 2; ++sub) {
            const int mat = l * 2 + sub;
            PH_BEGIN const float* xin = (l == 0 && sub == 0) ? PTR(0) : (const float*)XOUT; bf16* HMIX = (bf16*)(ws + WS_HMIX);
                for (int m = gwp; m < M; m += NGW) rms_row_to_bf16(xin + (size_t)m * DM, HMIX + (size_t)m * DM, lane);
                if (l == 0 && sub == 0) mkmv_pass((const float*)(ws + WS_MKVF), (bf16*)(ws + WS_MK), (bf16*)(ws + WS_MV), PTR(10), gwp, NGW, lane); }
            PH_END;
            if (l == 2 && sub == 0) {
                PH_BEGIN pg8::Gemm g{(const bf16*)(ws + WS_HMIX), (const bf16*)(ws + WS_WKV), M, NKV, DM}; pg8::StaticOrder S; S.init(M, NKV, G, bxp);
                    pg8::EpiKV E{(bf16*)(ws + WS_KSVS), 3072, (float*)(ws + WS_F)};
                    pg8::gemm_phase<pg8::EpiKV, pg8::StaticOrder, true, true>(lds, g, S, E, wavep); }
                PH_END;
                PH_BEGIN hn_pass((bf16*)(ws + WS_KSVS), 3072, 0, 12, PTR(21), gwp, NGW, lane);
#ifndef DBG_NO_CUM
                    fox_cumsum((const float*)(ws + WS_F), PTR(20), (float*)(ws + WS_CB), gwp, NGW, lane);
#endif
                    }
                PH_END;
            }
            PH_BEGIN pg8::Gemm g{(const bf16*)(ws + WS_HMIX), (const bf16*)(ws + WS_WUP) + (size_t)mat * NUP * DM, M, NUP, DM}; pg8::StaticOrder S; S.init(M, NUP, G, bxp);
                pg8::EpiSwiGLU E{(bf16*)(ws + WS_ACT), FF};
                pg8::gemm_phase<pg8::EpiSwiGLU, pg8::StaticOrder, true, true>(lds, g, S, E, wavep); }
            PH_END;
            PH_BEGIN pg8::Gemm g{(const bf16*)(ws + WS_ACT), (const bf16*)(ws + WS_WDN) + (size_t)mat * DM * FF, M, DM, FF}; pg8::StaticOrder S; S.init(M, DM, G, bxp);
                float* X = XOUT; const float* xin = (l == 0 && sub == 0) ? PTR(0) : (const float*)X;
                pg8::EpiResAdd E{xin, X, DM, 0.5f};
                pg8::gemm_phase<pg8::EpiResAdd, pg8::StaticOrder, true, true>(lds, g, S, E, wavep); }
            PH_END;
            if (sub == 0) {
                const int np = l < 2 ? NA : NB;
                PH_BEGIN const float* X = XOUT; bf16* HMIX = (bf16*)(ws + WS_HMIX);
                    for (int m = gwp; m < M; m += NGW) rms_row_to_bf16(X + (size_t)m * DM, HMIX + (size_t)m * DM, lane); }
                PH_END;
                PH_BEGIN const bf16* wt = l < 2 ? (const bf16*)(ws + WS_WAIN) + (size_t)l * NA * DM : (const bf16*)(ws + WS_WBIN) + (size_t)(l - 2) * NB * DM;
                    pg8::Gemm g{(const bf16*)(ws + WS_HMIX), wt, M, np, DM}; pg8::StaticOrder S; S.init(M, np, G, bxp);
                    pg8::EpiB16 E{(bf16*)(ws + WS_ACT), np};
                    pg8::gemm_phase<pg8::EpiB16, pg8::StaticOrder, true, true>(lds, g, S, E, wavep); }
                PH_END;
                if (l < 2) {
                    PH_BEGIN
#ifndef DBG_NO_PREP
                        gla_prep((const bf16*)(ws + WS_ACT), PTR(14) + l * 768, (bf16*)(ws + WS_KDT), (bf16*)(ws + WS_VT), (float*)(ws + WS_ACH), gwp, NGW, lane);
#endif
                        hn_pass((bf16*)(ws + WS_ACT), NA, A_QM, 4, PTR(9) + l * 128, gwp, NGW, lane); }
                    PH_END;
                    PH_BEGIN
#ifndef DBG_NO_SCAN
                        gla_scan((const bf16*)(ws + WS_ACT), (const bf16*)(ws + WS_KDT), (const bf16*)(ws + WS_VT), (const float*)(ws + WS_ACH), (bf16*)(ws + WS_OG), vcup, G, wavep, lane);
#endif
                    }
                    PH_END;
                } else {
                    PH_BEGIN
                        hn_pass((bf16*)(ws + WS_ACT), NB, B_Q, 12, PTR(17) + (l - 2) * 128, gwp, NGW, lane); hn_pass((bf16*)(ws + WS_ACT), NB, B_QM, 4, PTR(9) + l * 128, gwp, NGW, lane); }
                    PH_END;
                }
                PH_BEGIN
                    if (l < 2) gla_post((const bf16*)(ws + WS_OG), (const bf16*)(ws + WS_ACT), PTR(15) + l * 384, (bf16*)(ws + WS_HMIX), gwp, NGW, lane);
                    AttCfg c; c.PROJ = (const bf16*)(ws + WS_ACT); c.KSVS = (const bf16*)(ws + WS_KSVS); c.CB = (const float*)(ws + WS_CB); c.MK = (const bf16*)(ws + WS_MK) + (size_t)l * MROWS * 512; c.MV = (const bf16*)(ws + WS_MV) + (size_t)l * MROWS * 512;
                    c.MIX = (bf16*)(ws + WS_HMIX); c.np = np; c.qmcol = l < 2 ? A_QM : B_QM; c.fox = l >= 2; c.vcu = vcup; c.G = G;
                    __syncthreads();
#ifndef DBG_NO_ATT
                    att_phase(c, (char*)lds_raw, wavep);
#endif
                    }
                PH_END;
                PH_BEGIN pg8::Gemm g{(const bf16*)(ws + WS_HMIX), (const bf16*)(ws + WS_WOUT) + (size_t)l * DM * DM, M, DM, DM}; pg8::StaticOrder S; S.init(M, DM, G, bxp);
                    float* X = XOUT;
                    pg8::EpiResAdd E{X, X, DM, 1.0f};
                    pg8::gemm_phase<pg8::EpiResAdd, pg8::StaticOrder, true, true>(lds, g, S, E, wavep); }
                PH_END;
            }
        }
    }
#undef PH_ON
#undef PH_END
#undef WSP
#undef PH_BEGIN
#undef XOUT
}

extern "C" void kernel_launch(void* const* d_in, const int* in_sizes, int n_in, void* d_out, int out_size, void* d_ws, size_t ws_size, hipStream_t stream) {
    static int grid = 0;
    if (grid == 0) {
        if (n_in != 22 || in_sizes[0] != M * DM || out_size != M * DM || ws_size < WS_END) { fprintf(stderr, "kernel_launch: unexpected shapes (n_in %d, in0 %d, out %d, ws %zu < %zu); nothing launched\n", n_in, n_in > 0 ? in_sizes[0] : -1, out_size, ws_size, (size_t)WS_END); grid = -1; return; }
        int dev = 0, cus = 0, per_cu = 0;
        if (hipGetDevice(&dev) != hipSuccess || hipDeviceGetAttribute(&cus, hipDeviceAttributeMultiprocessorCount, dev) != hipSuccess) { fprintf(stderr, "kernel_launch: device query failed\n"); grid = -1; return; }
        if (hipFuncSetAttribute((const void*)mega_fwd, hipFuncAttributeMaxDynamicSharedMemorySize, LDS_BYTES) != hipSuccess) { fprintf(stderr, "kernel_launch: hipFuncSetAttribute failed\n"); grid = -1; return; }
        if (hipOccupancyMaxActiveBlocksPerMultiprocessor(&per_cu, (const void*)mega_fwd, NWAVES * 64, LDS_BYTES) != hipSuccess || per_cu < 1)
            fprintf(stderr, "kernel_launch: note: occupancy query reports %d workgroups per CU\n", per_cu);
        (void)hipGetLastError();
        grid = cus;
    }
    if (grid < 0) return;
    (void)hipMemsetAsync((char*)d_ws + WS_CTL, 0, CTL_ZERO_BYTES, stream);
    Args a{};
    for (int i = 0; i < 22; ++i) a.in[i] = (const float*)d_in[i];
    a.out = (float*)d_out; a.ws = (unsigned char*)d_ws;
#if MK_PER_PHASE
    for (int p = 0; p < NPH && p < MK_STOP_PC; ++p) { a.lo = p; a.hi = p + 1; hipLaunchKernelGGL(mega_fwd, dim3(grid), dim3(NWAVES * 64), LDS_BYTES, stream, a); }
#else
    a.lo = 0; a.hi = NPH; hipLaunchKernelGGL(mega_fwd, dim3(grid), dim3(NWAVES * 64), LDS_BYTES, stream, a);
#endif
}
```

Before: 23.16 ms.

## Fuse RMSNorm into GEMM epilogues and split GLA scan into segment passes

Removes the standalone RMSNorm row passes. The residual-add epilogue now also writes a bf16 copy of x and atomically accumulates per-row sums of squares in fixed point, and downstream GEMM epilogues scale the accumulators by the cached inverse RMS. The sequential GLA scan is replaced by two parallel phases: per-segment states, then segment outputs. The change also restructures the weight-conversion load loop and adds REP_* repeat macros for profiling. This cuts full-tensor read/write passes and phase barriers, at the cost of 64-bit atomics, an extra memset and more workspace.

```diff
diff --git a/kernel.hip b/kernel.hip
--- a/kernel.hip
+++ b/kernel.hip
@@ -73,27 +73,48 @@
 }
 __device__ __forceinline__ float silu_f(float x) { return x * __builtin_amdgcn_rcpf(1.0f + __builtin_amdgcn_exp2f(-1.4426950408889634f * x)); }
 
+__device__ __forceinline__ float rinv_of(const float* ss, int row) { const float s = (float)((const unsigned long long*)ss)[row] * (1.0f / 16777216.0f); return 1.0f / sqrtf(s * (1.0f / 2048.f) + 1e-6f); }
+struct RinvCache {
+    const float* ss; PG8_LAS float* tab; mutable int pm_cached;
+    __device__ __forceinline__ void get(float (&ri)[2][4], const Unit& u, int wr, int wc, int fr) const {
+        PG8_LAS float* t = tab + (wr * 4 + wc) * 128;
+        if (u.pm != pm_cached) { pm_cached = u.pm; const int l = lane_id_v();
+            t[l] = rinv_of(ss, u.pm * BM + wr * 64 + l); t[64 + l] = rinv_of(ss, u.pm * BM + HALF + wr * 64 + l);
+            asm volatile("s_waitcnt lgkmcnt(0)" ::: "memory"); }
+#pragma unroll
+        for (int ai = 0; ai < 2; ++ai)
+#pragma unroll
+            for (int m = 0; m < 4; ++m) ri[ai][m] = t[ai * 64 + m * 16 + fr];
+    }
+};
 struct EpiSwiGLU {
     static constexpr bool PERM = true, AFTER_DRAIN = false;
-    bf16_t* O; int ldc;
+    bf16_t* O; int ldc; RinvCache rc;
     __device__ __forceinline__ void operator()(const f32x4 (&acc)[2][2][4][2], const Unit& u, int wr, int wc, int fr, int fq) const {
         const int row0 = u.pm * BM + wr * 64 + fr, col0 = u.pn * HALF + wc * 32 + 8 * fq;
+        float rit[2][4]; rc.get(rit, u, wr, wc, fr);
 #pragma unroll
         for (int ai = 0; ai < 2; ++ai)
 #pragma unroll
             for (int m = 0; m < 4; ++m) { bf16_t* rowp = O + (size_t)(row0 + ai * HALF + m * 16) * ldc + col0;
-                const f32x4 g0 = acc[ai][0][m][0], g1 = acc[ai][0][m][1], u0 = acc[ai][1][m][0], u1 = acc[ai][1][m][1];
+                const float ri = rit[ai][m];
+                const f32x4 g0 = acc[ai][0][m][0] * ri, g1 = acc[ai][0][m][1] * ri, u0 = acc[ai][1][m][0] * ri, u1 = acc[ai][1][m][1] * ri;
                 u32x4 w;
                 w.x = pkbf(silu_f(g0[0]) * u0[0], silu_f(g0[1]) * u0[1]); w.y = pkbf(silu_f(g0[2]) * u0[2], silu_f(g0[3]) * u0[3]);
                 w.z = pkbf(silu_f(g1[0]) * u1[0], silu_f(g1[1]) * u1[1]); w.w = pkbf(silu_f(g1[2]) * u1[2], silu_f(g1[3]) * u1[3]);
                 *(u32x4*)rowp = w; }
     }
 };
+typedef unsigned u32x2 __attribute__((ext_vector_type(2)));
 struct EpiResAdd {
-    static constexpr bool PERM = false, AFTER_DRAIN = false;
-    const float* base; float* out; int ldc; float scale;
+    static constexpr bool PERM = true, AFTER_DRAIN = false;
+    volatile PG8_LAS unsigned* PT; int slot_out, slot_ws; size_t xb_off, ss_off; int ldc; float scale;
     __device__ __forceinline__ void operator()(const f32x4 (&acc)[2][2][4][2], const Unit& u, int wr, int wc, int fr, int fq) const {
-        const int row0 = u.pm * BM + wr * 64 + fr, col0 = u.pn * BM + wc * 32 + 4 * fq;
+        typedef __attribute__((address_space(1))) unsigned char gchar;
+        float* out = (float*)(gchar*)(((unsigned long long)__builtin_amdgcn_readfirstlane(PT[2 * slot_out + 1]) << 32) | (unsigned)__builtin_amdgcn_readfirstlane(PT[2 * slot_out]));
+        unsigned char* ws = (unsigned char*)(gchar*)(((unsigned long long)__builtin_amdgcn_readfirstlane(PT[2 * slot_ws + 1]) << 32) | (unsigned)__builtin_amdgcn_readfirstlane(PT[2 * slot_ws]));
+        const float* base = out; bf16_t* xb = (bf16_t*)(ws + xb_off); float* ss = (float*)(ws + ss_off);
+        const int row0 = u.pm * BM + wr * 64 + fr, col0 = u.pn * BM + wc * 32 + 8 * fq;
 #pragma unroll
         for (int ai = 0; ai < 2; ++ai) {
             f32x4 b[4][2][2];
@@ -102,13 +123,19 @@
 #pragma unroll
                 for (int bj = 0; bj < 2; ++bj)
 #pragma unroll
-                    for (int n = 0; n < 2; ++n) b[m][bj][n] = *(const f32x4*)(base + off + bj * HALF + n * 16); }
-#pragma unroll
-            for (int m = 0; m < 4; ++m) { const size_t off = (size_t)(row0 + ai * HALF + m * 16) * ldc + col0;
-#pragma unroll
-                for (int bj = 0; bj < 2; ++bj)
-#pragma unroll
-                    for (int n = 0; n < 2; ++n) *(f32x4*)(out + off + bj * HALF + n * 16) = b[m][bj][n] + acc[ai][bj][m][n] * scale; }
+                    for (int n = 0; n < 2; ++n) b[m][bj][n] = *(const f32x4*)(base + off + bj * HALF + n * 4); }
+#pragma unroll
+            for (int m = 0; m < 4; ++m) { const size_t off = (size_t)(row0 + ai * HALF + m * 16) * ldc + col0; float q = 0.f;
+#pragma unroll
+                for (int bj = 0; bj < 2; ++bj) { const f32x4 x0 = b[m][bj][0] + acc[ai][bj][m][0] * scale, x1 = b[m][bj][1] + acc[ai][bj][m][1] * scale;
+                    *(f32x4*)(out + off + bj * HALF) = x0; *(f32x4*)(out + off + bj * HALF + 4) = x1;
+                    q += ((x0[0] * x0[0] + x0[1] * x0[1]) + (x0[2] * x0[2] + x0[3] * x0[3])) + ((x1[0] * x1[0] + x1[1] * x1[1]) + (x1[2] * x1[2] + x1[3] * x1[3]));
+                    u32x4 w; w.x = pkbf(x0[0], x0[1]); w.y = pkbf(x0[2], x0[3]); w.z = pkbf(x1[0], x1[1]); w.w = pkbf(x1[2], x1[3]); *(u32x4*)(xb + off + bj * HALF) = w; }
+                {
+                    q += __uint_as_float((unsigned)__builtin_amdgcn_ds_swizzle((int)__float_as_uint(q), (16 << 10) | 0x1f));
+                    const auto rr = __builtin_amdgcn_permlane32_swap(__float_as_uint(q), __float_as_uint(q), false, false);
+                    q = __uint_as_float(rr[0]) + __uint_as_float(rr[1]);
+                    if (fq == 0) atomicAdd((unsigned long long*)ss + row0 + ai * HALF + m * 16, (unsigned long long)(q * 16777216.0f)); } }
             asm volatile("" ::: "memory"); }
     }
 };
@@ -129,45 +156,47 @@
 };
 struct EpiB16 {
     static constexpr bool PERM = true, AFTER_DRAIN = false;
-    bf16_t* O; int ldc;
+    bf16_t* O; int ldc; RinvCache rc;
     __device__ __forceinline__ void operator()(const f32x4 (&acc)[2][2][4][2], const Unit& u, int wr, int wc, int fr, int fq) const {
         const int row0 = u.pm * BM + wr * 64 + fr, col0 = u.pn * BM + wc * 32 + 8 * fq;
+        float rit[2][4]; rc.get(rit, u, wr, wc, fr);
 #pragma unroll
         for (int ai = 0; ai < 2; ++ai)
 #pragma unroll
-            for (int m = 0; m < 4; ++m) { bf16_t* rowp = O + (size_t)(row0 + ai * HALF + m * 16) * ldc + col0;
-#pragma unroll
-                for (int bj = 0; bj < 2; ++bj) { const f32x4 v0 = acc[ai][bj][m][0], v1 = acc[ai][bj][m][1];
+            for (int m = 0; m < 4; ++m) { bf16_t* rowp = O + (size_t)(row0 + ai * HALF + m * 16) * ldc + col0; const float ri = rit[ai][m];
+#pragma unroll
+                for (int bj = 0; bj < 2; ++bj) { const f32x4 v0 = acc[ai][bj][m][0] * ri, v1 = acc[ai][bj][m][1] * ri;
                     u32x4 w; w.x = pkbf(v0[0], v0[1]); w.y = pkbf(v0[2], v0[3]); w.z = pkbf(v1[0], v1[1]); w.w = pkbf(v1[2], v1[3]);
                     *(u32x4*)(rowp + bj * HALF) = w; } }
     }
 };
 struct EpiKV {
     static constexpr bool PERM = true, AFTER_DRAIN = false;
-    bf16_t* O; int ldc; float* F;
+    bf16_t* O; int ldc; float* F; RinvCache rc;
     __device__ __forceinline__ void operator()(const f32x4 (&acc)[2][2][4][2], const Unit& u, int wr, int wc, int fr, int fq) const {
         const int row0 = u.pm * BM + wr * 64 + fr;
+        float rit[2][4]; rc.get(rit, u, wr, wc, fr);
         if (u.pn < 12) {
             const int col0 = u.pn * BM + wc * 32 + 8 * fq;
 #pragma unroll
             for (int ai = 0; ai < 2; ++ai)
 #pragma unroll
-                for (int m = 0; m < 4; ++m) { bf16_t* rowp = O + (size_t)(row0 + ai * HALF + m * 16) * ldc + col0;
-#pragma unroll
-                    for (int bj = 0; bj < 2; ++bj) { const f32x4 v0 = acc[ai][bj][m][0], v1 = acc[ai][bj][m][1];
+                for (int m = 0; m < 4; ++m) { bf16_t* rowp = O + (size_t)(row0 + ai * HALF + m * 16) * ldc + col0; const float ri = rit[ai][m];
+#pragma unroll
+                    for (int bj = 0; bj < 2; ++bj) { const f32x4 v0 = acc[ai][bj][m][0] * ri, v1 = acc[ai][bj][m][1] * ri;
                         u32x4 w; w.x = pkbf(v0[0], v0[1]); w.y = pkbf(v0[2], v0[3]); w.z = pkbf(v1[0], v1[1]); w.w = pkbf(v1[2], v1[3]);
                         *(u32x4*)(rowp + bj * HALF) = w; } }
         } else if (wc == 0 && fq < 2) {
 #pragma unroll
             for (int ai = 0; ai < 2; ++ai)
 #pragma unroll
-                for (int m = 0; m < 4; ++m) { float* rowp = F + (size_t)(row0 + ai * HALF + m * 16) * 16 + 8 * fq;
-                    *(f32x4*)(rowp) = acc[ai][0][m][0]; *(f32x4*)(rowp + 4) = acc[ai][0][m][1]; }
+                for (int m = 0; m < 4; ++m) { float* rowp = F + (size_t)(row0 + ai * HALF + m * 16) * 16 + 8 * fq; const float ri = rit[ai][m];
+                    *(f32x4*)(rowp) = acc[ai][0][m][0] * ri; *(f32x4*)(rowp + 4) = acc[ai][0][m][1] * ri; }
         }
     }
 };
 template <class Epi, class Sched, bool ALIGN_EPI = false, bool SP2 = false>
-__device__ __forceinline__ void gemm_phase(PG8_LAS unsigned char* lds, const Gemm g, const Sched& S, const Epi& E, const int wave_in) {
+__device__ __forceinline__ void gemm_phase(PG8_LAS unsigned char* lds, const Gemm g, const Sched& S, const Epi E, const int wave_in) {
     const int tid_l = wave_in * 64 + lane_id_v();
     const int tid = tid_l, wid = wave_in, lane = tid & 63, wr = wid >> 2, wc = wid & 3, fr = lane & 15, fq = lane >> 4;
     const int K = g.K, nt = K / BK;
@@ -491,7 +520,40 @@
 #ifndef MK_STOP_PC
 #define MK_STOP_PC 1000
 #endif
-constexpr int NPH = 50;
+#ifndef REP_CVT
+#define REP_CVT 1
+#endif
+#ifndef REP_MEMG
+#define REP_MEMG 1
+#endif
+#ifndef REP_NORM
+#define REP_NORM 1
+#endif
+#ifndef REP_KVG
+#define REP_KVG 1
+#endif
+#ifndef REP_UP
+#define REP_UP 1
+#endif
+#ifndef REP_DN
+#define REP_DN 1
+#endif
+#ifndef REP_IN
+#define REP_IN 1
+#endif
+#ifndef REP_PREP
+#define REP_PREP 1
+#endif
+#ifndef REP_SCAN
+#define REP_SCAN 1
+#endif
+#ifndef REP_ATT
+#define REP_ATT 1
+#endif
+#ifndef REP_OUT
+#define REP_OUT 1
+#endif
+constexpr int NPH = 40;
 
 constexpr int BATCH = 8, SEQ = 4096, DM = 2048, M = BATCH * SEQ, FF = 5632, NUP = 2 * FF, DEPTH = 4;
 constexpr int NA = 5888, NB = 3584, NKV = 3328, NMEMW = 4096;
@@ -502,15 +564,16 @@
 
 constexpr size_t MiB = 1u << 20;
 constexpr size_t WS_CTL = 0, CTL_ZERO_BYTES = 1 * MiB;
-constexpr size_t WS_CB = 1 * MiB, WS_F = 3 * MiB, WS_ACH = 5 * MiB, WS_MEMB = 8 * MiB, WS_MKVF = 16 * MiB, WS_MK = 48 * MiB, WS_MV = 56 * MiB;
+constexpr size_t WS_CB = 1 * MiB, WS_F = 3 * MiB, WS_ACH = 5 * MiB, WS_DSEG = 7 * MiB, WS_MEMB = 8 * MiB, WS_MKVF = 16 * MiB, WS_MK = 48 * MiB, WS_MV = 56 * MiB;
 constexpr size_t WS_WUP = 64 * MiB, WS_WDN = 416 * MiB, WS_WAIN = 592 * MiB, WS_WBIN = 638 * MiB, WS_WOUT = 666 * MiB, WS_WKV = 698 * MiB, WS_WMEM = 711 * MiB;
-constexpr size_t WS_HMIX = 728 * MiB, WS_ACT = 856 * MiB, WS_KDT = 1224 * MiB, WS_VT = 1272 * MiB, WS_OG = 1368 * MiB, WS_KSVS = 1224 * MiB, WS_END = 1464 * MiB;
+constexpr size_t WS_HMIX = 728 * MiB, WS_ACT = 856 * MiB, WS_KDT = 1224 * MiB, WS_VT = 1272 * MiB, WS_OG = 1368 * MiB, WS_KSVS = 1224 * MiB, WS_FST = 1464 * MiB, WS_QF = 1528 * MiB, WS_XB2 = 1416 * MiB, WS_SS = 1576 * MiB, WS_END = 1580 * MiB;
+constexpr size_t SS_BYTES = (size_t)13 * M * 8;
 static_assert(WS_WUP + 8 * (size_t)NUP * DM * 2 <= WS_WDN && WS_WDN + 8 * (size_t)DM * FF * 2 <= WS_WAIN && WS_WAIN + 2 * (size_t)NA * DM * 2 <= WS_WBIN && WS_WBIN + 2 * (size_t)NB * DM * 2 <= WS_WOUT &&
               WS_WOUT + 4 * (size_t)DM * DM * 2 <= WS_WKV && WS_WKV + (size_t)NKV * DM * 2 <= WS_WMEM && WS_WMEM + (size_t)NMEMW * DM * 2 <= WS_HMIX && WS_HMIX + (size_t)M * DM * 2 <= WS_ACT &&
-              WS_ACT + (size_t)M * NA * 2 <= WS_KDT && WS_KDT + (size_t)2048 * 192 * 64 * 2 <= WS_VT && WS_VT + (size_t)2048 * 384 * 64 * 2 <= WS_OG && WS_OG + (size_t)M * 1536 * 2 <= WS_END &&
+              WS_ACT + (size_t)M * NA * 2 <= WS_KDT && WS_KDT + (size_t)2048 * 192 * 64 * 2 <= WS_VT && WS_VT + (size_t)2048 * 384 * 64 * 2 <= WS_OG && WS_OG + (size_t)M * 1536 * 2 <= WS_FST && WS_FST + (size_t)384 * 7 * 24 * 64 * 16 <= WS_QF && WS_QF + (size_t)2048 * 192 * 64 * 2 <= WS_SS && WS_SS + SS_BYTES <= WS_END && WS_XB2 >= WS_KSVS + (size_t)M * 3072 * 2 && WS_XB2 + (size_t)M * DM * 2 <= WS_SS &&
               WS_KSVS + (size_t)M * 3072 * 2 <= WS_END && WS_MKVF + (size_t)MROWS * NMEMW * 4 <= WS_MK && WS_MEMB + (size_t)MROWS * DM * 2 <= WS_MKVF, "d_ws map");
 constexpr int CW_TMO = 0, CW_BAR = 4096;
-constexpr int RING_BYTES = 131072, LDSCTL_OFF = RING_BYTES, MISC_OFF = LDSCTL_OFF + 320, LDS_BYTES = 147456;
+constexpr int RING_BYTES = 131072, LDSCTL_OFF = RING_BYTES, MISC_OFF = LDSCTL_OFF + 320, RTAB_OFF = LDSCTL_OFF + 1024  , LDS_BYTES = 147456;
 
 #define GAS __attribute__((address_space(1)))
 #define LAS __attribute__((address_space(3)))
@@ -604,9 +667,14 @@
 __device__ __forceinline__ int launder(int v) { asm volatile("" : "+v"(v)); return v; }
 __device__ __forceinline__ int lane_id() { return lane_id_v(); }
 __device__ __forceinline__ void cvt_item(const float* W, int ldw, int srccol, const float* gain, float scale, bf16* Bt, int K, int dstrow, int k0, LAS float* scr, int lane) {
-#pragma unroll 8
-    for (int i = 0; i < 32; ++i) { const int kk = 2 * i + (lane >> 5); const float g = gain ? gain[k0 + kk] * scale : scale;
-        scr[kk * 33 + (lane & 31)] = W[(size_t)(k0 + kk) * ldw + srccol + (lane & 31)] * g; }
+    float v[32], g[32];
+    const float* src = W + (size_t)(k0 + (lane >> 5)) * ldw + srccol + (lane & 31);
+#pragma unroll
+    for (int i = 0; i < 32; ++i) v[i] = src[(size_t)(2 * i) * ldw];
+#pragma unroll
+    for (int i = 0; i < 32; ++i) g[i] = gain ? gain[k0 + 2 * i + (lane >> 5)] * scale : scale;
+#pragma unroll
+    for (int i = 0; i < 32; ++i) scr[(2 * i + (lane >> 5)) * 33 + (lane & 31)] = v[i] * g[i];
     LDS_WAIT();
     const int c = lane & 7;
 #pragma unroll
@@ -625,9 +693,23 @@
 #pragma unroll
     for (int j = 0; j < 8; ++j) o8[64 * j] = (unsigned long long)pkbf(v[j].x * rinv, v[j].y * rinv) | ((unsigned long long)pkbf(v[j].z * rinv, v[j].w * rinv) << 32);
 }
+__device__ __forceinline__ void xb_row(const float* xrow, float* xcopy, bf16* orow, float* ssrow, int lane) {
+    const f32x4* xr = (const f32x4*)xrow + lane;
+    f32x4 v[8]; float s = 0.f;
+#pragma unroll
+    for (int j = 0; j < 8; ++j) { v[j] = xr[64 * j]; s += (v[j].x * v[j].x + v[j].y * v[j].y) + (v[j].z * v[j].z + v[j].w * v[j].w); }
+    s = wave_sum(s);
+    if (lane == 0) *(unsigned long long*)ssrow = (unsigned long long)(s * 16777216.0f);
+    f32x4* xc = (f32x4*)xcopy + lane;
+#pragma unroll
+    for (int j = 0; j < 8; ++j) xc[64 * j] = v[j];
+    unsigned long long* o8 = (unsigned long long*)orow + lane;
+#pragma unroll
+    for (int j = 0; j < 8; ++j) o8[64 * j] = (unsigned long long)pkbf(v[j].x, v[j].y) | ((unsigned long long)pkbf(v[j].z, v[j].w) << 32);
+}
 struct InPtrs { const float *x, *mem, *ffn_norm, *w1, *w3, *w2, *mix_norm, *mem_norm, *w_mem_kv, *mem_q_norm, *mem_k_norm, *w_out, *a_w_in, *a_w_gate_up, *a_b_gate, *a_out_norm, *b_w_in, *b_q_norm, *kv_norm, *w_kv, *b_f, *k_norm; };
 
-__device__ __forceinline__ void convert_phase(volatile LAS unsigned* PT, unsigned char* ws, LAS unsigned char* lds, int gw, int NGW, int lane, int wave) {
+__device__ __forceinline__ void convert_phase(volatile LAS unsigned* PT, unsigned char* ws, float* xout, LAS unsigned char* lds, int gw, int NGW, int lane, int wave) {
     InPtrs I;
     I.x = ldp(PT, 0); I.mem = ldp(PT, 1); I.ffn_norm = ldp(PT, 2); I.w1 = ldp(PT, 3); I.w3 = ldp(PT, 4); I.w2 = ldp(PT, 5); I.mix_norm = ldp(PT, 6); I.mem_norm = ldp(PT, 7);
     I.w_mem_kv = ldp(PT, 8); I.mem_q_norm = ldp(PT, 9); I.mem_k_norm = ldp(PT, 10); I.w_out = ldp(PT, 11); I.a_w_in = ldp(PT, 12); I.a_w_gate_up = ldp(PT, 13); I.a_b_gate = ldp(PT, 14);
@@ -680,6 +762,7 @@
         v4u o; o.x = pkbf(a[0], a[1]); o.y = pkbf(a[2], a[3]); o.z = pkbf(a[4], a[5]); o.w = pkbf(a[6], a[7]);
         *(v4u*)(WKV + (size_t)(3072 + n) * DM + k0) = o; }
     for (int m = gw; m < MROWS; m += NGW) rms_row_to_bf16(I.mem + (size_t)m * DM, (bf16*)(ws + WS_MEMB) + (size_t)m * DM, lane);
+    for (int m = gw; m < M; m += NGW) xb_row(I.x + (size_t)m * DM, xout + (size_t)m * DM, (bf16*)(ws + WS_HMIX) + (size_t)m * DM, (float*)(ws + WS_SS) + 2 * (size_t)m, lane);
 }
 __device__ __forceinline__ void hn_pass(bf16* buf, int pitch, int col0, int nheads, const float* gain, int gw, int NGW, int lane) {
     const int l16 = lane & 15; const int ntask4 = M * nheads / 4;
@@ -711,7 +794,8 @@
         o.z = pkbf(b.x * rinv * g1[0], b.y * rinv * g1[1]); o.w = pkbf(b.z * rinv * g1[2], b.w * rinv * g1[3]);
         *(v4u*)((kv ? MV : MK) + ((size_t)l * MROWS + row) * 512 + hh * 128 + 8 * l16) = o; }
 }
-__device__ __forceinline__ void gla_prep(const bf16* PROJ, const float* b_gate  , bf16* KDT, bf16* VT, float* ACH, int gw, int NGW, int lane) {
+__device__ __forceinline__ void gla_prep(const bf16* PROJ, const float* b_gate  , bf16* KDT, bf16* VT, bf16* QF, float* ACH, int gw, int NGW, int lane) {
+    const int r = lane & 31, hi = lane >> 5;
     for (int t = gw; t < 2048; t += NGW) {
         const int b = t >> 8, c = (t >> 2) & 63, h = t & 3; const int ci = (b * 4 + h) * 64 + c;
         const bf16* P = PROJ + ((size_t)b * SEQ + c * 64) * NA;
@@ -722,66 +806,137 @@
 #pragma unroll
             for (int j = 0; j < 64; ++j) { const float gp = bf2f(pg[(size_t)j * NA]) + bias; run += logsig(gp) * (1.0f / 16.0f); cum[j] = run; }
             ACH[ci * 192 + d] = __expf(run);
-            bf16* dst = KDT + ((size_t)ci * 192 + d) * 64;
+            bf16* dst = KDT + ((size_t)(ci * 6 + cg * 2 + hi) * 4 * 64 + r) * 8;
 #pragma unroll
             for (int j8 = 0; j8 < 8; ++j8) { float kd[8];
 #pragma unroll
                 for (int e = 0; e < 8; ++e) { const int j = 8 * j8 + e; kd[e] = bf2f(pk[(size_t)j * NA]) * __expf(run - cum[j]); }
                 v4u o; o.x = pkbf(kd[0], kd[1]); o.y = pkbf(kd[2], kd[3]); o.z = pkbf(kd[4], kd[5]); o.w = pkbf(kd[6], kd[7]);
-                *(v4u*)(dst + 8 * j8) = o; } }
-        for (int cg = 0; cg < 6; ++cg) { const int dv = cg * 64 + lane; const bf16* pv = P + A_V + h * 384 + dv; bf16* dst = VT + ((size_t)ci * 384 + dv) * 64;
-#pragma unroll
-            for (int j8 = 0; j8 < 8; ++j8) { unsigned r[8];
-#pragma unroll
-                for (int e = 0; e < 8; ++e) r[e] = pv[(size_t)(8 * j8 + e) * NA];
-                v4u o; o.x = r[0] | (r[1] << 16); o.y = r[2] | (r[3] << 16); o.z = r[4] | (r[5] << 16); o.w = r[6] | (r[7] << 16);
-                *(v4u*)(dst + 8 * j8) = o; } }
-    }
-}
-__device__ __forceinline__ void gla_scan(const bf16* PROJ, const bf16* KDT, const bf16* VT, const float* ACH, bf16* OG, int vcu, int G, int wave, int lane) {
+                *(v4u*)(dst + ((j8 >> 1) * 64 + (j8 & 1) * 32) * 8) = o; } }
+        for (int cg = 0; cg < 6; ++cg) { const int dv = cg * 64 + lane; const bf16* pv = P + A_V + h * 384 + dv;
+            bf16* dst = VT + ((size_t)(ci * 12 + cg * 2 + hi) * 4 * 64 + r) * 8;
+#pragma unroll
+            for (int j8 = 0; j8 < 8; ++j8) { unsigned rr[8];
+#pragma unroll
+                for (int e = 0; e < 8; ++e) rr[e] = pv[(size_t)(8 * j8 + e) * NA];
+                v4u o; o.x = rr[0] | (rr[1] << 16); o.y = rr[2] | (rr[3] << 16); o.z = rr[4] | (rr[5] << 16); o.w = rr[6] | (rr[7] << 16);
+                *(v4u*)(dst + ((j8 >> 1) * 64 + (j8 & 1) * 32) * 8) = o; } }
+        { const bf16* pq = P + (size_t)r * NA + A_Q + h * 192 + 4 * hi; bf16* dst = QF + ((size_t)ci * 24 * 64 + lane) * 8;
+#pragma unroll
+            for (int tt = 0; tt < 2; ++tt)
+#pragma unroll
+                for (int mt = 0; mt < 6; ++mt)
+#pragma unroll
+                    for (int s2 = 0; s2 < 2; ++s2) { const bf16* p = pq + (size_t)tt * 32 * NA + 32 * mt + 16 * s2;
+                        const uint2 a = *(const uint2*)p, c2 = *(const uint2*)(p + 8);
+                        v4u o = {a.x, a.y, c2.x, c2.y};
+                        *(v4u*)(dst + (size_t)((tt * 6 + mt) * 2 + s2) * 64 * 8) = o; } }
+    }
+}
+__device__ __forceinline__ void gla_update(f32x16 (&S)[6], const bf16* kd, const bf16* vt, const float* ac, int lane, int hi) {
+    const unsigned lo16 = (unsigned)lane * 16u;
+    bf16x8 vb[4];
+#pragma unroll
+    for (int s = 0; s < 4; ++s) vb[s] = *(const bf16x8*)((const char*)(vt + s * 512) + lo16);
+#pragma unroll
+    for (int half = 0; half < 2; ++half) {
+        bf16x8 ka[3][4]; f32x4 a4[3][4];
+#pragma unroll
+        for (int m3 = 0; m3 < 3; ++m3)
+#pragma unroll
+            for (int s = 0; s < 4; ++s) ka[m3][s] = *(const bf16x8*)((const char*)(kd + ((3 * half + m3) * 4 + s) * 512) + lo16);
+#pragma unroll
+        for (int m3 = 0; m3 < 3; ++m3)
+#pragma unroll
+            for (int i4 = 0; i4 < 4; ++i4) a4[m3][i4] = *(const f32x4*)((const char*)(ac + 32 * (3 * half + m3) + 8 * i4) + (unsigned)hi * 16u);
+        __builtin_amdgcn_sched_barrier(0);
+#pragma unroll
+        for (int m3 = 0; m3 < 3; ++m3) { const int mt = 3 * half + m3;
+#pragma unroll
+            for (int i4 = 0; i4 < 4; ++i4)
+#pragma unroll
+                for (int e = 0; e < 4; ++e) S[mt][4 * i4 + e] *= a4[m3][i4][e];
+#pragma unroll
+            for (int s = 0; s < 4; ++s) S[mt] = __builtin_amdgcn_mfma_f32_32x32x16_bf16(ka[m3][s], vb[s], S[mt], 0, 0, 0); }
+        __builtin_amdgcn_sched_barrier(0);
+    }
+}
+__device__ __forceinline__ void gla_output(const f32x16 (&S)[6], const bf16* qf, bf16* og, int lane, int r, int hi) {
+    const unsigned lo16 = (unsigned)lane * 16u;
+    f32x16 o0, o1;
+#pragma unroll
+    for (int i = 0; i < 16; ++i) { o0[i] = 0.f; o1[i] = 0.f; }
+#pragma unroll
+    for (int half = 0; half < 2; ++half) {
+        bf16x8 qa[3][2][2];
+#pragma unroll
+        for (int m3 = 0; m3 < 3; ++m3)
+#pragma unroll
+            for (int s = 0; s < 2; ++s) { qa[m3][s][0] = *(const bf16x8*)((const char*)(qf + ((0 * 6 + 3 * half + m3) * 2 + s) * 512) + lo16); qa[m3][s][1] = *(const bf16x8*)((const char*)(qf + ((1 * 6 + 3 * half + m3) * 2 + s) * 512) + lo16); }
+        __builtin_amdgcn_sched_barrier(0);
+#pragma unroll
+        for (int m3 = 0; m3 < 3; ++m3) { const int mt = 3 * half + m3;
+#pragma unroll
+            for (int s = 0; s < 2; ++s) {
+                v4u xw; xw.x = pkbf(S[mt][8 * s + 0], S[mt][8 * s + 1]); xw.y = pkbf(S[mt][8 * s + 2], S[mt][8 * s + 3]); xw.z = pkbf(S[mt][8 * s + 4], S[mt][8 * s + 5]); xw.w = pkbf(S[mt][8 * s + 6], S[mt][8 * s + 7]);
+                const bf16x8 xs = __builtin_bit_cast(bf16x8, xw);
+                o0 = __builtin_amdgcn_mfma_f32_32x32x16_bf16(qa[m3][s][0], xs, o0, 0, 0, 0);
+                o1 = __builtin_amdgcn_mfma_f32_32x32x16_bf16(qa[m3][s][1], xs, o1, 0, 0, 0); } }
+        __builtin_amdgcn_sched_barrier(0);
+    }
+#pragma unroll
+    for (int i = 0; i < 16; ++i) { const int row = (i & 3) + 8 * (i >> 2) + 4 * hi;
+        const float v0 = o0[i], v1 = o1[i]; const float n0 = XCH1(v0), n1 = XCH1(v1);
+        if ((r & 1) == 0) { *(unsigned*)(og + (size_t)row * 1536) = pkbf(v0, n0); *(unsigned*)(og + (size_t)(32 + row) * 1536) = pkbf(v1, n1); } }
+}
+__device__ __forceinline__ void gla_seg_states(const bf16* KDT, const bf16* VT, const float* ACH, float* FST, float* DSEG, int gw, int NGW, int lane) {
     const int r = lane & 31, hi = lane >> 5;
-    for (int u = wave * G + vcu; u < 384; u += NWAVES * G) {
-        const int bh = u / 12, n32 = u - bh * 12, b = bh >> 2, h = bh & 3;
+    for (int idx = gw * 64 + lane; idx < 32 * 8 * 192; idx += NGW * 64) { const int bh = idx / (8 * 192), rem = idx - bh * (8 * 192), g = rem / 192, k = rem - g * 192;
+        float d = 1.f;
+#pragma unroll
+        for (int c = 0; c < 8; ++c) d *= ACH[(size_t)(bh * 64 + 8 * g + c) * 192 + k];
+        DSEG[idx] = d; }
+    for (int t = gw; t < 384 * 7; t += NGW) { const int g = t / 384, u = t - g * 384; const int bh = u / 12, n32 = u - bh * 12;
         f32x16 S[6];
 #pragma unroll
         for (int mt = 0; mt < 6; ++mt)
 #pragma unroll
             for (int i = 0; i < 16; ++i) S[mt][i] = 0.f;
-        for (int c = 0; c < 64; ++c) { const int ci = bh * 64 + c; const size_t t0 = (size_t)b * SEQ + c * 64;
-            const bf16* kd = KDT + (size_t)ci * 192 * 64; const bf16* vt = VT + ((size_t)ci * 384 + n32 * 32) * 64; const float* ac = ACH + ci * 192;
-            bf16x8 vb[4];
-#pragma unroll
-            for (int s = 0; s < 4; ++s) vb[s] = *(const bf16x8*)(vt + (size_t)r * 64 + 16 * s + 8 * hi);
-#pragma unroll
-            for (int mt = 0; mt < 6; ++mt) {
-#pragma unroll
-                for (int i4 = 0; i4 < 4; ++i4) { const f32x4 a4 = *(const f32x4*)(ac + 32 * mt + 8 * i4 + 4 * hi);
-#pragma unroll
-                    for (int e = 0; e < 4; ++e) S[mt][4 * i4 + e] *= a4[e]; }
-#pragma unroll
-                for (int s = 0; s < 4; ++s) { const bf16x8 ka = *(const bf16x8*)(kd + (size_t)(32 * mt + r) * 64 + 16 * s + 8 * hi);
-                    S[mt] = __builtin_amdgcn_mfma_f32_32x32x16_bf16(ka, vb[s], S[mt], 0, 0, 0); } }
-            f32x16 o0, o1;
-#pragma unroll
-            for (int i = 0; i < 16; ++i) { o0[i] = 0.f; o1[i] = 0.f; }
-            const bf16* q0 = PROJ + (t0 + r) * NA + A_Q + h * 192; const bf16* q1 = q0 + (size_t)32 * NA;
-#pragma unroll
-            for (int mt = 0; mt < 6; ++mt)
-#pragma unroll
-                for (int s = 0; s < 2; ++s) {
-                    v4u xw; xw.x = pkbf(S[mt][8 * s + 0], S[mt][8 * s + 1]); xw.y = pkbf(S[mt][8 * s + 2], S[mt][8 * s + 3]); xw.z = pkbf(S[mt][8 * s + 4], S[mt][8 * s + 5]); xw.w = pkbf(S[mt][8 * s + 6], S[mt][8 * s + 7]);
-                    const bf16x8 xs = __builtin_bit_cast(bf16x8, xw);
-                    const int dk0 = 32 * mt + 16 * s + 4 * hi;
-                    const uint2 a0 = *(const uint2*)(q0 + dk0), a1 = *(const uint2*)(q0 + dk0 + 8), c0 = *(const uint2*)(q1 + dk0), c1 = *(const uint2*)(q1 + dk0 + 8);
-                    v4u qa = {a0.x, a0.y, a1.x, a1.y}, qc = {c0.x, c0.y, c1.x, c1.y};
-                    o0 = __builtin_amdgcn_mfma_f32_32x32x16_bf16(__builtin_bit_cast(bf16x8, qa), xs, o0, 0, 0, 0);
-                    o1 = __builtin_amdgcn_mfma_f32_32x32x16_bf16(__builtin_bit_cast(bf16x8, qc), xs, o1, 0, 0, 0); }
-            bf16* og = OG + t0 * 1536 + h * 384 + n32 * 32 + r;
-#pragma unroll
-            for (int i = 0; i < 16; ++i) { const int row = (i & 3) + 8 * (i >> 2) + 4 * hi;
-                const float v0 = o0[i], v1 = o1[i]; const float n0 = XCH1(v0), n1 = XCH1(v1);
-                if ((r & 1) == 0) { *(unsigned*)(og + (size_t)row * 1536) = pkbf(v0, n0); *(unsigned*)(og + (size_t)(32 + row) * 1536) = pkbf(v1, n1); } }
-        }
+        for (int c = 8 * g; c < 8 * g + 8; ++c) { const int ci = bh * 64 + c;
+            gla_update(S, KDT + (size_t)ci * 192 * 64, VT + ((size_t)ci * 12 + n32) * 4 * 64 * 8, ACH + (size_t)ci * 192, lane, hi); }
+        f32x4* dst = (f32x4*)FST + (size_t)(u * 7 + g) * 24 * 64 + lane;
+#pragma unroll
+        for (int mt = 0; mt < 6; ++mt)
+#pragma unroll
+            for (int i4 = 0; i4 < 4; ++i4) dst[(mt * 4 + i4) * 64] = (f32x4){S[mt][4 * i4], S[mt][4 * i4 + 1], S[mt][4 * i4 + 2], S[mt][4 * i4 + 3]}; }
+}
+__device__ __forceinline__ void gla_seg_outputs(const bf16* QF, const bf16* KDT, const bf16* VT, const float* ACH, const float* FST, const float* DSEG, bf16* OG, int gw, int NGW, int lane) {
+    const int r = lane & 31, hi = lane >> 5;
+    for (int t = gw; t < 384 * 8; t += NGW) { const int g = t / 384, u = t - g * 384; const int bh = u / 12, n32 = u - bh * 12, b = bh >> 2, h = bh & 3;
+        f32x16 S[6];
+#pragma unroll
+        for (int mt = 0; mt < 6; ++mt)
+#pragma unroll
+            for (int i = 0; i < 16; ++i) S[mt][i] = 0.f;
+        for (int gp = 0; gp < g; ++gp) {
+            const float* fs = FST + (size_t)(u * 7 + gp) * 24 * 64 * 4; const float* ds = DSEG + (size_t)(bh * 8 + gp) * 192; const unsigned lo16 = (unsigned)lane * 16u, hi16 = (unsigned)hi * 16u;
+#pragma unroll
+            for (int half = 0; half < 2; ++half) { f32x4 f4[3][4], d4[3][4];
+#pragma unroll
+                for (int m3 = 0; m3 < 3; ++m3)
+#pragma unroll
+                    for (int i4 = 0; i4 < 4; ++i4) { f4[m3][i4] = *(const f32x4*)((const char*)(fs + ((3 * half + m3) * 4 + i4) * 256) + lo16); d4[m3][i4] = *(const f32x4*)((const char*)(ds + 32 * (3 * half + m3) + 8 * i4) + hi16); }
+                __builtin_amdgcn_sched_barrier(0);
+#pragma unroll
+                for (int m3 = 0; m3 < 3; ++m3)
+#pragma unroll
+                    for (int i4 = 0; i4 < 4; ++i4)
+#pragma unroll
+                        for (int e = 0; e < 4; ++e) S[3 * half + m3][4 * i4 + e] = S[3 * half + m3][4 * i4 + e] * d4[m3][i4][e] + f4[m3][i4][e];
+                __builtin_amdgcn_sched_barrier(0); } }
+        for (int c = 8 * g; c < 8 * g + 8; ++c) { const int ci = bh * 64 + c; const size_t t0 = (size_t)b * SEQ + c * 64;
+            gla_update(S, KDT + (size_t)ci * 192 * 64, VT + ((size_t)ci * 12 + n32) * 4 * 64 * 8, ACH + (size_t)ci * 192, lane, hi);
+            gla_output(S, QF + (size_t)ci * 192 * 64, OG + t0 * 1536 + h * 384 + n32 * 32 + r, lane, r, hi); }
     }
 }
 __device__ __forceinline__ void gla_post(const bf16* OG, const bf16* PROJ, const float* onorm  , bf16* MIX, int gw, int NGW, int lane) {
@@ -876,26 +1031,22 @@
 
     PH_BEGIN
 #ifndef DBG_NO_CVT
-        convert_phase(PT, ws, lds, gwp, NGW, lane, wavep);
+        for (int rep = 0; rep < REP_CVT; ++rep) convert_phase(PT, ws, XOUT, lds, gwp, NGW, lane, wavep);
 #endif
     }
     PH_END;
     PH_BEGIN pg8::Gemm g{(const bf16*)(ws + WS_MEMB), (const bf16*)(ws + WS_WMEM), MROWS, NMEMW, DM}; pg8::StaticOrder S; S.init(MROWS, NMEMW, G, bxp);
         pg8::EpiF32 E{(float*)(ws + WS_MKVF), NMEMW};
-        pg8::gemm_phase<pg8::EpiF32, pg8::StaticOrder, true, true>(lds, g, S, E, wavep); }
+        for (int rep = 0; rep < REP_MEMG; ++rep) pg8::gemm_phase<pg8::EpiF32, pg8::StaticOrder, true, true>(lds, g, S, E, wavep); }
     PH_END;
 
     for (int l = 0; l < DEPTH; ++l) {
         for (int sub = 0; sub < 2; ++sub) {
             const int mat = l * 2 + sub;
-            PH_BEGIN const float* xin = (l == 0 && sub == 0) ? PTR(0) : (const float*)XOUT; bf16* HMIX = (bf16*)(ws + WS_HMIX);
-                for (int m = gwp; m < M; m += NGW) rms_row_to_bf16(xin + (size_t)m * DM, HMIX + (size_t)m * DM, lane);
-                if (l == 0 && sub == 0) mkmv_pass((const float*)(ws + WS_MKVF), (bf16*)(ws + WS_MK), (bf16*)(ws + WS_MV), PTR(10), gwp, NGW, lane); }
-            PH_END;
             if (l == 2 && sub == 0) {
                 PH_BEGIN pg8::Gemm g{(const bf16*)(ws + WS_HMIX), (const bf16*)(ws + WS_WKV), M, NKV, DM}; pg8::StaticOrder S; S.init(M, NKV, G, bxp);
-                    pg8::EpiKV E{(bf16*)(ws + WS_KSVS), 3072, (float*)(ws + WS_F)};
-                    pg8::gemm_phase<pg8::EpiKV, pg8::StaticOrder, true, true>(lds, g, S, E, wavep); }
+                    pg8::EpiKV E{(bf16*)(ws + WS_KSVS), 3072, (float*)(ws + WS_F), pg8::RinvCache{(const float*)(ws + WS_SS) + (size_t)6 * M * 2, (LAS float*)(lds + RTAB_OFF), -1}};
+                    for (int rep = 0; rep < REP_KVG; ++rep) pg8::gemm_phase<pg8::EpiKV, pg8::StaticOrder, true, true>(lds, g, S, E, wavep); }
                 PH_END;
                 PH_BEGIN hn_pass((bf16*)(ws + WS_KSVS), 3072, 0, 12, PTR(21), gwp, NGW, lane);
 #ifndef DBG_NO_CUM
@@ -904,36 +1055,41 @@
                     }
                 PH_END;
             }
-            PH_BEGIN pg8::Gemm g{(const bf16*)(ws + WS_HMIX), (const bf16*)(ws + WS_WUP) + (size_t)mat * NUP * DM, M, NUP, DM}; pg8::StaticOrder S; S.init(M, NUP, G, bxp);
-                pg8::EpiSwiGLU E{(bf16*)(ws + WS_ACT), FF};
-                pg8::gemm_phase<pg8::EpiSwiGLU, pg8::StaticOrder, true, true>(lds, g, S, E, wavep); }
+            PH_BEGIN if (l == 0 && sub == 0) mkmv_pass((const float*)(ws + WS_MKVF), (bf16*)(ws + WS_MK), (bf16*)(ws + WS_MV), PTR(10), gwp, NGW, lane);
+                pg8::Gemm g{(const bf16*)(ws + (sub ? WS_XB2 : WS_HMIX)), (const bf16*)(ws + WS_WUP) + (size_t)mat * NUP * DM, M, NUP, DM}; pg8::StaticOrder S; S.init(M, NUP, G, bxp);
+                pg8::EpiSwiGLU E{(bf16*)(ws + WS_ACT), FF, pg8::RinvCache{(const float*)(ws + WS_SS) + (size_t)(3 * l + 2 * sub) * M * 2, (LAS float*)(lds + RTAB_OFF), -1}};
+                for (int rep = 0; rep < REP_UP; ++rep) pg8::gemm_phase<pg8::EpiSwiGLU, pg8::StaticOrder, true, true>(lds, g, S, E, wavep); }
             PH_END;
             PH_BEGIN pg8::Gemm g{(const bf16*)(ws + WS_ACT), (const bf16*)(ws + WS_WDN) + (size_t)mat * DM * FF, M, DM, FF}; pg8::StaticOrder S; S.init(M, DM, G, bxp);
-                float* X = XOUT; const float* xin = (l == 0 && sub == 0) ? PTR(0) : (const float*)X;
-                pg8::EpiResAdd E{xin, X, DM, 0.5f};
-                pg8::gemm_phase<pg8::EpiResAdd, pg8::StaticOrder, true, true>(lds, g, S, E, wavep); }
+                float* X = XOUT;
+                const int ssid = (l == DEPTH - 1 && sub == 1) ? 12 : (sub ? 3 * (l + 1) : 3 * l + 1);
+                { pg8::EpiResAdd E{PT, PT_OUT, PT_WS, WS_HMIX, WS_SS + (size_t)ssid * M * 8, DM, 0.5f};
+                  pg8::gemm_phase<pg8::EpiResAdd, pg8::StaticOrder, true, true>(lds, g, S, E, wavep); }
+#if REP_DN > 1
+                for (int rep = 1; rep < REP_DN; ++rep) { pg8::EpiResAdd E{PT, PT_OUT, PT_WS, WS_XB2, WS_SS + (size_t)12 * M * 8, DM, 0.f}; pg8::gemm_phase<pg8::EpiResAdd, pg8::StaticOrder, true, true>(lds, g, S, E, wavep); }
+#endif
+                }
             PH_END;
             if (sub == 0) {
                 const int np = l < 2 ? NA : NB;
-                PH_BEGIN const float* X = XOUT; bf16* HMIX = (bf16*)(ws + WS_HMIX);
-                    for (int m = gwp; m < M; m += NGW) rms_row_to_bf16(X + (size_t)m * DM, HMIX + (size_t)m * DM, lane); }
-                PH_END;
                 PH_BEGIN const bf16* wt = l < 2 ? (const bf16*)(ws + WS_WAIN) + (size_t)l * NA * DM : (const bf16*)(ws + WS_WBIN) + (size_t)(l - 2) * NB * DM;
                     pg8::Gemm g{(const bf16*)(ws + WS_HMIX), wt, M, np, DM}; pg8::StaticOrder S; S.init(M, np, G, bxp);
-                    pg8::EpiB16 E{(bf16*)(ws + WS_ACT), np};
-                    pg8::gemm_phase<pg8::EpiB16, pg8::StaticOrder, true, true>(lds, g, S, E, wavep); }
+                    pg8::EpiB16 E{(bf16*)(ws + WS_ACT), np, pg8::RinvCache{(const float*)(ws + WS_SS) + (size_t)(3 * l + 1) * M * 2, (LAS float*)(lds + RTAB_OFF), -1}};
+                    for (int rep = 0; rep < REP_IN; ++rep) pg8::gemm_phase<pg8::EpiB16, pg8::StaticOrder, true, true>(lds, g, S, E, wavep); }
                 PH_END;
                 if (l < 2) {
                     PH_BEGIN
 #ifndef DBG_NO_PREP
-                        gla_prep((const bf16*)(ws + WS_ACT), PTR(14) + l * 768, (bf16*)(ws + WS_KDT), (bf16*)(ws + WS_VT), (float*)(ws + WS_ACH), gwp, NGW, lane);
+                        for (int rep = 0; rep < REP_PREP; ++rep) gla_prep((const bf16*)(ws + WS_ACT), PTR(14) + l * 768, (bf16*)(ws + WS_KDT), (bf16*)(ws + WS_VT), (bf16*)(ws + WS_QF), (float*)(ws + WS_ACH), gwp, NGW, lane);
 #endif
                         hn_pass((bf16*)(ws + WS_ACT), NA, A_QM, 4, PTR(9) + l * 128, gwp, NGW, lane); }
                     PH_END;
                     PH_BEGIN
-#ifndef DBG_NO_SCAN
-                        gla_scan((const bf16*)(ws + WS_ACT), (const bf16*)(ws + WS_KDT), (const bf16*)(ws + WS_VT), (const float*)(ws + WS_ACH), (bf16*)(ws + WS_OG), vcup, G, wavep, lane);
-#endif
+                        for (int rep = 0; rep < REP_SCAN; ++rep) gla_seg_states((const bf16*)(ws + WS_KDT), (const bf16*)(ws + WS_VT), (const float*)(ws + WS_ACH), (float*)(ws + WS_FST), (float*)(ws + WS_DSEG), gwp, NGW, lane);
+                    }
+                    PH_END;
+                    PH_BEGIN
+                        for (int rep = 0; rep < REP_SCAN; ++rep) gla_seg_outputs((const bf16*)(ws + WS_QF), (const bf16*)(ws + WS_KDT), (const bf16*)(ws + WS_VT), (const float*)(ws + WS_ACH), (const float*)(ws + WS_FST), (const float*)(ws + WS_DSEG), (bf16*)(ws + WS_OG), gwp, NGW, lane);
                     }
                     PH_END;
                 } else {
@@ -947,14 +1103,18 @@
                     c.MIX = (bf16*)(ws + WS_HMIX); c.np = np; c.qmcol = l < 2 ? A_QM : B_QM; c.fox = l >= 2; c.vcu = vcup; c.G = G;
                     __syncthreads();
 #ifndef DBG_NO_ATT
-                    att_phase(c, (char*)lds_raw, wavep);
+                    for (int rep = 0; rep < REP_ATT; ++rep) att_phase(c, (char*)lds_raw, wavep);
 #endif
                     }
                 PH_END;
                 PH_BEGIN pg8::Gemm g{(const bf16*)(ws + WS_HMIX), (const bf16*)(ws + WS_WOUT) + (size_t)l * DM * DM, M, DM, DM}; pg8::StaticOrder S; S.init(M, DM, G, bxp);
                     float* X = XOUT;
-                    pg8::EpiResAdd E{X, X, DM, 1.0f};
-                    pg8::gemm_phase<pg8::EpiResAdd, pg8::StaticOrder, true, true>(lds, g, S, E, wavep); }
+                    { pg8::EpiResAdd E{PT, PT_OUT, PT_WS, WS_XB2, WS_SS + (size_t)(3 * l + 2) * M * 8, DM, 1.0f};
+                      pg8::gemm_phase<pg8::EpiResAdd, pg8::StaticOrder, true, true>(lds, g, S, E, wavep); }
+#if REP_OUT > 1
+                    for (int rep = 1; rep < REP_OUT; ++rep) { pg8::EpiResAdd E{PT, PT_OUT, PT_WS, WS_XB2, WS_SS + (size_t)12 * M * 8, DM, 0.f}; pg8::gemm_phase<pg8::EpiResAdd, pg8::StaticOrder, true, true>(lds, g, S, E, wavep); }
+#endif
+                    }
                 PH_END;
             }
         }
@@ -980,6 +1140,7 @@
     }
     if (grid < 0) return;
     (void)hipMemsetAsync((char*)d_ws + WS_CTL, 0, CTL_ZERO_BYTES, stream);
+    (void)hipMemsetAsync((char*)d_ws + WS_SS, 0, SS_BYTES, stream);
     Args a{};
     for (int i = 0; i < 22; ++i) a.in[i] = (const float*)d_in[i];
     a.out = (float*)d_out; a.ws = (unsigned char*)d_ws;
```

After: 21.82 ms. 1.06x faster.
